# Performance work log

Hardware: AMD Instinct MI355X
Metric: run time of the kernel (lower is better)

## Reference

```python
"""Hybrid decoder trunk: 4 layers, YOCO-style dual path.

Layers 0..DEPTH//2-1 (mixer A): sandwich-normed token-mixing sub-layer with three
LongNet dilated sliding-window head groups plus 4 memory cross-attention heads,
then a sandwich-normed SwiGLU FFN.
After the last A layer (including its FFN) one RMSNorm + projection produces all
key/value-side tensors of native sparse attention (compressed-block K/V via a
block MLP, selection-branch K/V, window-branch K/V), shared by every B layer.
Layers DEPTH//2.. (mixer B): NSA heads (compressed, top-k selected, sliding
window, sigmoid-gated) plus 4 memory heads, then SwiGLU FFN, all sandwich-normed.
Inputs: x (BATCH, SEQ, D_MODEL), mem (BATCH, 256, D_MODEL), weights.
Output: (BATCH, SEQ, D_MODEL).
"""
import math
import jax, jax.numpy as jnp
from jax import lax

D_MODEL = 2048
BATCH = 4
SEQ = 2048
DEPTH = 4

HEAD_DIM = D_MODEL // 16
N_MEM = 256
MEM_HEADS = 4
DIL_GROUPS = ((128, 1), (512, 4), (2048, 16))
A_HEADS_PER_GROUP = D_MODEL // 256
A_BLOCK = 128
B_HEADS = 12
B_KV_GROUPS = 4
CMP_LEN = 32
CMP_STRIDE = 16
CMP_HIDDEN = 512
SLC_LEN = 64
SLC_TOPK = 16
SLC_Q_CHUNK = 16
SEL_FORCE = 1e4
WIN_LEN = 512
WIN_BLOCK = 128
D_FF = ((8 * D_MODEL // 3 + 255) // 256) * 256


def rmsnorm(x, g, eps=1e-6):
    xf = x.astype(jnp.float32)
    y = xf * lax.rsqrt(jnp.mean(xf * xf, axis=-1, keepdims=True) + eps)
    return (y * g.astype(jnp.float32)).astype(x.dtype)


def alibi_slopes(n):
    return 2.0 ** (-8.0 * jnp.arange(1, n + 1, dtype=jnp.float32) / n)


def masked_softmax(s, valid):
    """Softmax over last axis with mask; empty rows give zeros. Returns (p, lse)."""
    s = jnp.where(valid, s, -jnp.inf)
    m = jnp.max(s, axis=-1, keepdims=True)
    m = jnp.where(jnp.isfinite(m), m, 0.0)
    e = jnp.where(valid, jnp.exp(s - m), 0.0)
    den = jnp.maximum(jnp.sum(e, axis=-1, keepdims=True), 1e-30)
    return e / den, (m + jnp.log(den))[..., 0]


def banded_attention(q, k, v, slopes, max_dist, blk, pos_scale):
    """Causal banded attention: query t sees keys s with 0 <= t-s <= max_dist.
    q (B,L,H,D); k,v (B,L,G,D), H = G*r; ALiBi distance = (t-s)*pos_scale.
    Returns out (B,L,H,D), lse (B,L,H)."""
    B, L, H, D = q.shape
    G = k.shape[2]
    r = H // G
    nb = -(-L // blk)
    Lp = nb * blk
    n_prev = -(-max_dist // blk)
    qb = jnp.pad(q, ((0, 0), (0, Lp - L), (0, 0), (0, 0))).reshape(B, nb, blk, G, r, D)

    def band(t):
        t = jnp.pad(t, ((0, 0), (n_prev * blk, Lp - L), (0, 0), (0, 0)))
        t = t.reshape(B, nb + n_prev, blk, G, D)
        return jnp.concatenate([t[:, j:j + nb] for j in range(n_prev + 1)], axis=2)

    kb, vb = band(k), band(v)
    s = jnp.einsum('bnqgrd,bnkgd->bngrqk', qb, kb,
                   preferred_element_type=jnp.float32) / math.sqrt(D)
    qpos = jnp.arange(nb)[:, None] * blk + jnp.arange(blk)[None, :]
    kpos = jnp.arange(nb)[:, None] * blk + jnp.arange((n_prev + 1) * blk)[None, :] - n_prev * blk
    dist = qpos[:, :, None] - kpos[:, None, :]
    valid = (dist >= 0) & (dist <= max_dist) & (kpos[:, None, :] >= 0)
    bias = -slopes.reshape(1, G, r, 1, 1) * (dist * pos_scale).astype(jnp.float32)[:, None, None]
    p, lse = masked_softmax(s + bias, valid[:, None, None])
    o = jnp.einsum('bngrqk,bnkgd->bnqgrd', p.astype(v.dtype), vb).reshape(B, Lp, H, D)[:, :L]
    lse = lse.transpose(0, 1, 4, 2, 3).reshape(B, Lp, H)[:, :L]
    return o, lse


def dilated_attention(q, k, v):
    """LongNet mixture of dilations. q,k,v (B,S,3*Hg,D), group-major heads.
    Group g attends to distances 0,d,2d,..,w (keys gathered by stride d);
    head j of every group merged with weights softmax_g(lse). Returns (B,S,Hg,D)."""
    B, S, _, D = q.shape
    Hg = A_HEADS_PER_GROUP
    slopes = alibi_slopes(len(DIL_GROUPS) * Hg)
    outs, lses = [], []
    for gi, (w, d) in enumerate(DIL_GROUPS):
        sl = slice(gi * Hg, (gi + 1) * Hg)

        def to_cls(t):
            return t.reshape(B, S // d, d, Hg, D).transpose(0, 2, 1, 3, 4).reshape(B * d, S // d, Hg, D)

        o, lse = banded_attention(to_cls(q[:, :, sl]), to_cls(k[:, :, sl]), to_cls(v[:, :, sl]),
                                  slopes[sl], w // d, A_BLOCK, d)
        outs.append(o.reshape(B, d, S // d, Hg, D).transpose(0, 2, 1, 3, 4).reshape(B, S, Hg, D))
        lses.append(lse.reshape(B, d, S // d, Hg).transpose(0, 2, 1, 3).reshape(B, S, Hg))
    alpha = jax.nn.softmax(jnp.stack(lses, 0), axis=0)
    o = jnp.sum(alpha[..., None] * jnp.stack(outs, 0).astype(jnp.float32), axis=0)
    return o.astype(q.dtype)


def memory_attention(q, mem_n, w_kv):
    """q (B,S,MEM_HEADS,D) cross-attends the 256 memory tokens."""
    B, M, _ = mem_n.shape
    kv = (mem_n @ w_kv).reshape(B, M, 2, MEM_HEADS, HEAD_DIM)
    s = jnp.einsum('bshd,bmhd->bhsm', q, kv[:, :, 0],
                   preferred_element_type=jnp.float32) / math.sqrt(HEAD_DIM)
    p = jax.nn.softmax(s, axis=-1)
    return jnp.einsum('bhsm,bmhd->bshd', p.astype(q.dtype), kv[:, :, 1])


def compress_blocks(kr, pe, w1, w2):
    """kr (B,S,G,D) -> compressed tokens (B,N,G,D); MLP over each block of CMP_LEN
    keys (stride CMP_STRIDE) with intra-block position embedding pe (CMP_LEN,D)."""
    B, S, G, D = kr.shape
    n = (S - CMP_LEN) // CMP_STRIDE + 1
    idx = jnp.arange(n)[:, None] * CMP_STRIDE + jnp.arange(CMP_LEN)[None, :]
    blk = kr[:, idx] + pe[:, None, :].astype(kr.dtype)
    blk = blk.transpose(0, 1, 3, 2, 4).reshape(B, n, G, CMP_LEN * D)
    return jax.nn.gelu(blk @ w1) @ w2


def nsa_shared_kv(h, g, w, pe, wk1, wk2, wv1, wv2):
    """All key/value-side NSA tensors, computed once from the stream h."""
    B, S, _ = h.shape
    kv = (rmsnorm(h, g) @ w).reshape(B, S, 6, B_KV_GROUPS, HEAD_DIM)
    kc = compress_blocks(kv[:, :, 0], pe[0], wk1, wk2)
    vc = compress_blocks(kv[:, :, 1], pe[1], wv1, wv2)
    return kc, vc, kv[:, :, 2], kv[:, :, 3], kv[:, :, 4], kv[:, :, 5]


def selected_attention(qg, ks, vs, sel, slopes):
    """qg (B,S,G,r,D); ks,vs (B,S,G,D); sel (B,S,G,k) selected block ids."""
    B, S, G, r, D = qg.shape
    kk = sel.shape[-1]
    n_sel = S // SLC_LEN
    kb = ks.reshape(B, n_sel, SLC_LEN, G, D).transpose(0, 3, 1, 2, 4)
    vb = vs.reshape(B, n_sel, SLC_LEN, G, D).transpose(0, 3, 1, 2, 4)
    C = min(SLC_Q_CHUNK, S)
    nC = S // C
    q_ch = qg.reshape(B, nC, C, G, r, D).transpose(1, 0, 2, 3, 4, 5)
    s_ch = sel.reshape(B, nC, C, G, kk).transpose(1, 0, 2, 3, 4)
    t_ch = jnp.arange(S).reshape(nC, C)
    bi = jnp.arange(B)[:, None, None, None]
    gi = jnp.arange(G)[None, None, :, None]
    sl = slopes.reshape(G, r)

    def one(args):
        qc, sc, tc = args
        kg = kb[bi, gi, sc]
        vg = vb[bi, gi, sc]
        s = jnp.einsum('bcgrd,bcgkld->bcgrkl', qc, kg,
                       preferred_element_type=jnp.float32) / math.sqrt(D)
        kpos = sc[..., None] * SLC_LEN + jnp.arange(SLC_LEN)
        dist = tc[None, :, None, None, None] - kpos
        bias = -sl[None, None, :, :, None, None] * dist[:, :, :, None].astype(jnp.float32)
        p, _ = masked_softmax((s + bias).reshape(B, C, G, r, kk * SLC_LEN),
                              (dist >= 0).reshape(B, C, G, 1, kk * SLC_LEN))
        p = p.reshape(B, C, G, r, kk, SLC_LEN)
        return jnp.einsum('bcgrkl,bcgkld->bcgrd', p.astype(vg.dtype), vg)

    o = lax.map(one, (q_ch, s_ch, t_ch))
    return o.transpose(1, 0, 2, 3, 4, 5).reshape(B, S, G * r, D)


def nsa_attention(q, gates, shared):
    """q (B,S,H,D); gates (B,S,H,3) in (0,1). Returns (B,S,H,D)."""
    kc, vc, ks, vs, kw, vw = shared
    B, S, H, D = q.shape
    G = B_KV_GROUPS
    r = H // G
    slopes = alibi_slopes(H)
    sl = slopes.reshape(G, r)
    qg = q.reshape(B, S, G, r, D)
    t = jnp.arange(S)
    n_cmp = kc.shape[1]
    cend = jnp.arange(n_cmp) * CMP_STRIDE + CMP_LEN - 1
    dist_c = t[:, None] - cend[None, :]
    s = jnp.einsum('bsgrd,bngd->bsgrn', qg, kc,
                   preferred_element_type=jnp.float32) / math.sqrt(D)
    bias = -sl[None, :, :, None] * dist_c[:, None, None, :].astype(jnp.float32)
    p_c, _ = masked_softmax(s + bias, (dist_c >= 0)[:, None, None, :])
    o_cmp = jnp.einsum('bsgrn,bngd->bsgrd', p_c.astype(vc.dtype), vc).reshape(B, S, H, D)
    n_sel = S // SLC_LEN
    cs = jnp.arange(n_cmp) * CMP_STRIDE
    ss = jnp.arange(n_sel) * SLC_LEN
    ov = jnp.clip(jnp.minimum(cs[:, None] + CMP_LEN, ss[None, :] + SLC_LEN)
                  - jnp.maximum(cs[:, None], ss[None, :]), 0).astype(jnp.float32) / CMP_LEN
    imp = jnp.einsum('bsgrn,nj->bsgj', p_c, ov)
    jb = jnp.arange(n_sel)[None, :]
    cur = (t // SLC_LEN)[:, None]
    forced = (jb == 0) | (jb == cur) | (jb == cur - 1)
    imp = jnp.where(forced[:, None], SEL_FORCE, jnp.where((jb > cur)[:, None], -SEL_FORCE, imp))
    _, sel = lax.top_k(imp, min(SLC_TOPK, n_sel))
    o_slc = selected_attention(qg, ks, vs, sel, slopes)
    o_win, _ = banded_attention(q, kw, vw, slopes, WIN_LEN - 1, WIN_BLOCK, 1)
    o = (gates[..., 0:1] * o_cmp.astype(jnp.float32) + gates[..., 1:2] * o_slc.astype(jnp.float32)
         + gates[..., 2:3] * o_win.astype(jnp.float32))
    return o.astype(q.dtype)


def mixer_a(u, mem_n, w_in, w_mem_kv, w_out):
    B, S, _ = u.shape
    na = len(DIL_GROUPS) * A_HEADS_PER_GROUP
    proj = u @ w_in
    qkv = proj[..., :3 * na * HEAD_DIM].reshape(B, S, 3, na, HEAD_DIM)
    mq = proj[..., 3 * na * HEAD_DIM:].reshape(B, S, MEM_HEADS, HEAD_DIM)
    o_dil = dilated_attention(qkv[:, :, 0], qkv[:, :, 1], qkv[:, :, 2])
    o_mem = memory_attention(mq, mem_n, w_mem_kv)
    return jnp.concatenate([o_dil.reshape(B, S, -1), o_mem.reshape(B, S, -1)], axis=-1) @ w_out


def mixer_b(u, mem_n, shared, w_in, w_mem_kv, w_out):
    B, S, _ = u.shape
    qd = B_HEADS * HEAD_DIM
    proj = u @ w_in
    q = proj[..., :qd].reshape(B, S, B_HEADS, HEAD_DIM)
    gates = jax.nn.sigmoid(proj[..., qd:qd + 3 * B_HEADS].astype(jnp.float32)).reshape(B, S, B_HEADS, 3)
    mq = proj[..., qd + 3 * B_HEADS:].reshape(B, S, MEM_HEADS, HEAD_DIM)
    o_nsa = nsa_attention(q, gates, shared)
    o_mem = memory_attention(mq, mem_n, w_mem_kv)
    return jnp.concatenate([o_nsa.reshape(B, S, -1), o_mem.reshape(B, S, -1)], axis=-1) @ w_out


def swiglu(u, w_gu, w_down):
    gu = u @ w_gu
    return (jax.nn.silu(gu[..., :D_FF]) * gu[..., D_FF:]) @ w_down


def setup_inputs(seed: int = 0) -> dict:
    key = jax.random.key(seed)
    ks = jax.random.split(key, 17)
    n_a = DEPTH // 2
    n_b = DEPTH - n_a
    na = len(DIL_GROUPS) * A_HEADS_PER_GROUP
    a_cols = 3 * na * HEAD_DIM + MEM_HEADS * HEAD_DIM
    b_cols = B_HEADS * HEAD_DIM + 3 * B_HEADS + MEM_HEADS * HEAD_DIM
    a_out_in = A_HEADS_PER_GROUP * HEAD_DIM + MEM_HEADS * HEAD_DIM
    b_out_in = B_HEADS * HEAD_DIM + MEM_HEADS * HEAD_DIM
    f = jnp.float32

    def w(k, shape, fan_in):
        return jax.random.normal(k, shape, f) * fan_in ** -0.5

    return {
        "x": jax.random.normal(ks[0], (BATCH, SEQ, D_MODEL), f),
        "mem": jax.random.normal(ks[1], (BATCH, N_MEM, D_MODEL), f),
        "norm_g": 1.0 + 0.01 * jax.random.normal(ks[2], (DEPTH, 5, D_MODEL), f),
        "a_w_in": w(ks[3], (n_a, D_MODEL, a_cols), D_MODEL),
        "a_w_out": w(ks[4], (n_a, a_out_in, D_MODEL), a_out_in),
        "b_w_in": w(ks[5], (n_b, D_MODEL, b_cols), D_MODEL),
        "b_w_out": w(ks[6], (n_b, b_out_in, D_MODEL), b_out_in),
        "mem_w_kv": w(ks[7], (DEPTH, D_MODEL, 2 * MEM_HEADS * HEAD_DIM), D_MODEL),
        "ffn_w_gu": w(ks[8], (DEPTH, D_MODEL, 2 * D_FF), D_MODEL),
        "ffn_w_down": w(ks[9], (DEPTH, D_FF, D_MODEL), D_FF),
        "kv_norm_g": 1.0 + 0.01 * jax.random.normal(ks[10], (D_MODEL,), f),
        "kv_w": w(ks[11], (D_MODEL, 6 * B_KV_GROUPS * HEAD_DIM), D_MODEL),
        "cmp_pe": 0.02 * jax.random.normal(ks[12], (2, CMP_LEN, HEAD_DIM), f),
        "cmp_wk1": w(ks[13], (CMP_LEN * HEAD_DIM, CMP_HIDDEN), CMP_LEN * HEAD_DIM),
        "cmp_wk2": w(ks[14], (CMP_HIDDEN, HEAD_DIM), CMP_HIDDEN),
        "cmp_wv1": w(ks[15], (CMP_LEN * HEAD_DIM, CMP_HIDDEN), CMP_LEN * HEAD_DIM),
        "cmp_wv2": w(ks[16], (CMP_HIDDEN, HEAD_DIM), CMP_HIDDEN),
    }


def reference(x, mem, norm_g, a_w_in, a_w_out, b_w_in, b_w_out, mem_w_kv, ffn_w_gu,
              ffn_w_down, kv_norm_g, kv_w, cmp_pe, cmp_wk1, cmp_wk2, cmp_wv1, cmp_wv2):
    n_a = DEPTH // 2
    shared = None
    for l in range(DEPTH):
        g = norm_g[l]
        mem_n = rmsnorm(mem, g[4])
        u = rmsnorm(x, g[0])
        if l < n_a:
            o = mixer_a(u, mem_n, a_w_in[l], mem_w_kv[l], a_w_out[l])
        else:
            if l == n_a:
                shared = nsa_shared_kv(x, kv_norm_g, kv_w, cmp_pe, cmp_wk1, cmp_wk2, cmp_wv1, cmp_wv2)
            o = mixer_b(u, mem_n, shared, b_w_in[l - n_a], mem_w_kv[l], b_w_out[l - n_a])
        x = x + rmsnorm(o, g[1])
        x = x + rmsnorm(swiglu(rmsnorm(x, g[2]), ffn_w_gu[l], ffn_w_down[l]), g[3])
    return x
```

## Files before the change

### kernel.hip

```cpp
#include <hip/hip_runtime.h>
#include <hip/hip_cooperative_groups.h>
#include <cstdio>
#include <cstring>
namespace cg = cooperative_groups;
#define REP_P0 1
#define REP_GEMM 1
#define REP_ATT 1
#define REP_ATTA 1
#define REP_B1 1
#define REP_B2 1
#define REP_SYNC 1

#define LAS __attribute__((address_space(3)))
typedef unsigned short bf16_t;
typedef short bf16x8 __attribute__((ext_vector_type(8)));
typedef float f32x4 __attribute__((ext_vector_type(4)));
typedef float f32x2 __attribute__((ext_vector_type(2)));
typedef unsigned u32x4 __attribute__((ext_vector_type(4)));
typedef unsigned u32x2 __attribute__((ext_vector_type(2)));
typedef __bf16 bf16x2_t __attribute__((ext_vector_type(2)));

constexpr int D_MODEL = 2048, NTOK = 8192, SEQ = 2048, NBATCH = 4, DFF = 5632, HD = 128;
constexpr int A_COLS = 9728, B_COLS_SRC = 2084, B_COLS = 2304, NCMP = 127;
constexpr int NWAVES = 8, NTHREADS = 512;
constexpr int LDS_MAIN = 131072; constexpr int LDS_BYTES = LDS_MAIN + 64;

constexpr size_t SZ_WAIN = (size_t)A_COLS * 2048 * 2, SZ_WAOUT = (size_t)2048 * 1536 * 2, SZ_WBIN = (size_t)B_COLS * 2048 * 2, SZ_WBOUT = (size_t)2048 * 2048 * 2;
constexpr size_t SZ_WGU = (size_t)11264 * 2048 * 2, SZ_WDOWN = (size_t)2048 * 5632 * 2, SZ_WC1 = (size_t)512 * 4096 * 2, SZ_WC2 = (size_t)256 * 512 * 2;
constexpr size_t WS_WAIN = 0;
constexpr size_t WS_WAOUT = WS_WAIN + 2 * SZ_WAIN;
constexpr size_t WS_WBIN = WS_WAOUT + 2 * SZ_WAOUT;
constexpr size_t WS_WBOUT = WS_WBIN + 2 * SZ_WBIN;
constexpr size_t WS_WMEM = WS_WBOUT + 2 * SZ_WBOUT;
constexpr size_t WS_WGU = WS_WMEM + (size_t)4096 * 2048 * 2;
constexpr size_t WS_WDOWN = WS_WGU + 4 * SZ_WGU;
constexpr size_t WS_WKV = WS_WDOWN + 4 * SZ_WDOWN;
constexpr size_t WS_WC1 = WS_WKV + (size_t)3072 * 2048 * 2;
constexpr size_t WS_WC2 = WS_WC1 + 2 * SZ_WC1;
constexpr size_t WS_PROJ = WS_WC2 + 2 * SZ_WC2;
constexpr size_t WS_OBUF = WS_PROJ + (size_t)NTOK * A_COLS * 2;
constexpr size_t WS_XH = WS_OBUF + (size_t)NTOK * 2048 * 4;
constexpr size_t WS_CAT = WS_XH + (size_t)NTOK * 2048 * 2;
constexpr size_t WS_KVS = WS_CAT + (size_t)NTOK * 2048 * 2;
constexpr size_t WS_MEMKV = WS_KVS + (size_t)NTOK * 3072 * 2;
constexpr size_t WS_MEMHAT = WS_MEMKV + (size_t)1024 * 4096 * 2;
constexpr size_t WS_HID = WS_MEMHAT + (size_t)1024 * 2048 * 2;
constexpr size_t WS_KCV = WS_HID + (size_t)2 * 2048 * 512 * 2;
constexpr size_t WS_SEL = WS_KCV + (size_t)2 * 2048 * 256 * 2;
constexpr size_t WS_BAR = WS_SEL + (size_t)NTOK * 4 * 4;
constexpr size_t WS_BAR_BYTES = 16384;
constexpr size_t WS_END = WS_BAR + WS_BAR_BYTES;

#define LDS_WAIT() asm volatile("s_waitcnt lgkmcnt(0)" ::: "memory")
__device__ __forceinline__ unsigned f2bf(float f) { unsigned u = __builtin_bit_cast(unsigned, f); return (u + 0x7fffu + ((u >> 16) & 1u)) >> 16; }
__device__ __forceinline__ unsigned pk2(float lo, float hi) { const f32x2 v = {lo, hi}; return __builtin_bit_cast(unsigned, __builtin_convertvector(v, bf16x2_t)); }
__device__ __forceinline__ float bflo(unsigned w) { return __builtin_bit_cast(float, w << 16); }
__device__ __forceinline__ float bfhi(unsigned w) { return __builtin_bit_cast(float, w & 0xffff0000u); }
__device__ __forceinline__ float wave_sum(float v) {
#pragma unroll
    for (int o = 1; o < 64; o <<= 1) v += __shfl_xor(v, o);
    return v;
}
__device__ __forceinline__ float wave_max(float v) {
#pragma unroll
    for (int o = 1; o < 64; o <<= 1) v = fmaxf(v, __shfl_xor(v, o));
    return v;
}


#define XB_TMO      128
#define XB_XCNT(j)  (256  + 64 * (j))
#define XB_XSUB(j)  (1280 + 64 * (j))
#define XB_XGEN(j)  (2304 + 64 * (j))
#define XB_TOP      3328
#define XB_TOPGEN   3392
#define XCD_BAR_WORDS 3456
#define XB_SPIN_CAP (1u << 18)
__device__ __forceinline__ unsigned xb_ld(unsigned* p)              { return __hip_atomic_load(p, __ATOMIC_RELAXED, __HIP_MEMORY_SCOPE_AGENT); }
__device__ __forceinline__ unsigned xb_add(unsigned* p, unsigned v) { return __hip_atomic_fetch_add(p, v, __ATOMIC_RELAXED, __HIP_MEMORY_SCOPE_AGENT); }
__device__ __forceinline__ unsigned xb_xcc_id() { return (unsigned)__builtin_amdgcn_s_getreg((3 << 11) | 20) & 0xFu; }
#define XB_SPIN(cond, bar) do { unsigned _sp = 0; while (cond) { __builtin_amdgcn_s_sleep(1); \
    if ((++_sp & 255u) == 0u) { if (xb_ld(&(bar)[XB_TMO])) break; if (_sp > XB_SPIN_CAP) { atomicAdd(&(bar)[XB_TMO], 1u); break; } } } } while (0)
struct XcdBarrier { unsigned* bar; unsigned x; volatile LAS unsigned* st; };
__device__ __forceinline__ XcdBarrier xcd_barrier_post(unsigned* bar, volatile LAS unsigned* st) {
    XcdBarrier b; b.bar = bar; b.x = xb_xcc_id(); b.st = st;
    if (threadIdx.x == 0) (void)xb_add(&bar[XB_XCNT(b.x)], 1u);
    return b;
}
__device__ __forceinline__ void xcd_barrier_complete(unsigned* bar, unsigned x, unsigned& nloc, unsigned& nx) {
    const unsigned G = gridDim.x * gridDim.y * gridDim.z;
    unsigned sum, cnt, mine, sp = 0u;
    for (;;) {
        sum = 0u; cnt = 0u; mine = 0u;
#pragma unroll
        for (unsigned j = 0; j < 16; ++j) { const unsigned c = xb_ld(&bar[XB_XCNT(j)]); sum += c; cnt += (c > 0u) ? 1u : 0u; mine = (j == x) ? c : mine; }
        if (sum == G) break;
        __builtin_amdgcn_s_sleep(1);
        if ((++sp & 255u) == 0u) { if (xb_ld(&bar[XB_TMO])) break; if (sp > XB_SPIN_CAP) { atomicAdd(&bar[XB_TMO], 1u); break; } }
    }
    nloc = mine > 0u ? mine : 1u; nx = cnt > 0u ? cnt : 1u;
}
__device__ __forceinline__ void xcd_barrier(const XcdBarrier& b) {
    asm volatile("s_waitcnt vmcnt(0)" ::: "memory");
    __syncthreads();
    if (threadIdx.x == 0) {
        unsigned* bar = b.bar;
        __builtin_amdgcn_s_waitcnt(0);
        unsigned nloc = b.st[0], nx = b.st[1];
        if (nloc == 0u) { xcd_barrier_complete(bar, b.x, nloc, nx); b.st[0] = nloc; b.st[1] = nx; }
        const unsigned old = xb_add(&bar[XB_XSUB(b.x)], 1u);
        const unsigned gen = old / nloc;
        if (old + 1u == (gen + 1u) * nloc) {
            __builtin_amdgcn_fence(__ATOMIC_RELEASE, "agent");
            asm volatile("s_waitcnt vmcnt(0)" ::: "memory");
            const unsigned og = xb_add(&bar[XB_TOP], 1u);
            const unsigned tg = og / nx;
            if (og + 1u == (tg + 1u) * nx) xb_add(&bar[XB_TOPGEN], 1u);
            else XB_SPIN(xb_ld(&bar[XB_TOPGEN]) == tg, bar);
            __builtin_amdgcn_fence(__ATOMIC_ACQUIRE, "agent");
            xb_add(&bar[XB_XGEN(b.x)], 1u);
            asm volatile("s_waitcnt vmcnt(0)" ::: "memory");
        } else {
            XB_SPIN(xb_ld(&bar[XB_XGEN(b.x)]) == gen, bar);
            __builtin_amdgcn_fence(__ATOMIC_ACQUIRE, "agent");
            asm volatile("s_waitcnt vmcnt(0)" ::: "memory");
        }
    }
    __syncthreads();
}

namespace pg8 {
constexpr int BM = 256, BK = 64, HALF = 128, HTB = HALF * BK * 2, STAGE_BYTES = 8 * HTB, NXCD = 8, WGM = 8;
__device__ __forceinline__ int lds_byte(int r, int c) { const int st = (r >> 4) * 2 + (c >> 5), rr = r & 15, cc = c & 31, ob = rr * 64 + cc * 2; return st * 1024 + (ob ^ (((ob >> 9) & 1) << 5)); }
__device__ __forceinline__ void stage_rc(int b, int& R, int& C) { const int st = b / 1024, sb = b % 1024, swz = sb ^ (((sb >> 9) & 1) << 5); R = (st >> 1) * 16 + swz / 64; C = (st & 1) * 32 + (swz % 64) / 2; }
__device__ __forceinline__ int perm32(int rho) { const int n = rho >> 4, i = rho & 15; return 8 * (i >> 2) + 4 * n + (i & 3); }
struct Unit { int pm, pn; };
struct Gemm { const bf16_t* A; const bf16_t* Bt; int M, N, K; };
struct StaticOrder {
    int nM, nN, nwg, G, c;
    __device__ void init(int M, int N, int G_, int c_) { nM = M / BM; nN = N / BM; nwg = nM * nN; G = G_; c = c_; }
    __device__ bool next(int i, Unit& u) const {
        const long L = (long)i * G + c; if (L >= nwg) return false;
        int wgid = (int)L; { const int q = nwg / NXCD, r = nwg % NXCD, xcd = wgid % NXCD, off = wgid / NXCD; wgid = (xcd < r ? xcd * (q + 1) : r * (q + 1) + (xcd - r) * q) + off; }
        const int nig = WGM * nN, gid = wgid / nig, fm = gid * WGM, gsz = (nM - fm) < WGM ? (nM - fm) : WGM;
        u.pm = fm + ((wgid % nig) % gsz); u.pn = (wgid % nig) / gsz; return true;
    }
    __device__ __forceinline__ void a_ready(const Unit&) const {}
    __device__ __forceinline__ void done(const Unit&) const {}
};
__device__ __forceinline__ unsigned cvt_pk_bf16(float lo, float hi) { const f32x2 v = {lo, hi}; return __builtin_bit_cast(unsigned, __builtin_convertvector(v, bf16x2_t)); }

struct EpiF32 {
    static constexpr bool PERM = false;
    float* C; int ldc;
    __device__ __forceinline__ void operator()(const f32x4 (&acc)[2][2][4][2], const Unit& u, int wr, int wc, int fr, int fq) const {
        const int row0 = u.pm * BM + wr * 64 + fr, col0 = u.pn * BM + wc * 32 + 4 * fq;
#pragma unroll
        for (int ai = 0; ai < 2; ++ai)
#pragma unroll
            for (int m = 0; m < 4; ++m) { float* rowp = C + (size_t)(row0 + ai * HALF + m * 16) * ldc + col0;
#pragma unroll
                for (int bj = 0; bj < 2; ++bj)
#pragma unroll
                    for (int n = 0; n < 2; ++n) *(f32x4*)(rowp + bj * HALF + n * 16) = acc[ai][bj][m][n]; }
    }
};
__device__ __forceinline__ float gelu_tanh(float x) { const float t = 1.5957691216f * (x + 0.044715f * x * x * x); return x / (1.0f + __expf(-t)); }
template <int ACT  > struct EpiBf16 {
    static constexpr bool PERM = true;
    bf16_t* O; int ldc;
    int hm_heads, seq_shift;
    __device__ __forceinline__ void operator()(const f32x4 (&acc)[2][2][4][2], const Unit& u, int wr, int wc, int fr, int fq) const {
        const int row0 = u.pm * BM + wr * 64 + fr, col0 = u.pn * BM + wc * 32 + 8 * fq;
#pragma unroll
        for (int ai = 0; ai < 2; ++ai)
#pragma unroll
            for (int m = 0; m < 4; ++m) { const int row = row0 + ai * HALF + m * 16;
#pragma unroll
                for (int bj = 0; bj < 2; ++bj) { f32x4 v0 = acc[ai][bj][m][0], v1 = acc[ai][bj][m][1];
                    if (ACT == 1) {
#pragma unroll
                        for (int j = 0; j < 4; ++j) { v0[j] = gelu_tanh(v0[j]); v1[j] = gelu_tanh(v1[j]); } }
                    u32x4 w; w.x = cvt_pk_bf16(v0[0], v0[1]); w.y = cvt_pk_bf16(v0[2], v0[3]); w.z = cvt_pk_bf16(v1[0], v1[1]); w.w = cvt_pk_bf16(v1[2], v1[3]);
                    bf16_t* dst;
                    if (hm_heads > 0) { const int col = col0 + bj * HALF, b = row >> seq_shift, sq = row & ((1 << seq_shift) - 1);
                        dst = O + ((((size_t)(b * hm_heads + (col >> 7))) << seq_shift) + sq) * 128 + (col & 127); }
                    else dst = O + (size_t)row * ldc + col0 + bj * HALF;
                    *(u32x4*)dst = w; } }
    }
};
struct EpiSwiGLU {
    static constexpr bool PERM = true;
    bf16_t* O; int ldc;
    __device__ __forceinline__ void operator()(const f32x4 (&acc)[2][2][4][2], const Unit& u, int wr, int wc, int fr, int fq) const {
        const int row0 = u.pm * BM + wr * 64 + fr, col0 = u.pn * HALF + wc * 32 + 8 * fq;
#pragma unroll
        for (int ai = 0; ai < 2; ++ai)
#pragma unroll
            for (int m = 0; m < 4; ++m) { bf16_t* rowp = O + (size_t)(row0 + ai * HALF + m * 16) * ldc + col0;
                f32x4 v0, v1;
#pragma unroll
                for (int j = 0; j < 4; ++j) { const float g0 = acc[ai][0][m][0][j], g1 = acc[ai][0][m][1][j];
                    v0[j] = g0 / (1.0f + __expf(-g0)) * acc[ai][1][m][0][j]; v1[j] = g1 / (1.0f + __expf(-g1)) * acc[ai][1][m][1][j]; }
                u32x4 w; w.x = cvt_pk_bf16(v0[0], v0[1]); w.y = cvt_pk_bf16(v0[2], v0[3]); w.z = cvt_pk_bf16(v1[0], v1[1]); w.w = cvt_pk_bf16(v1[2], v1[3]);
                *(u32x4*)rowp = w; }
    }
};

template <class Epi, class Sched>
__device__ __forceinline__ void gemm_phase(LAS unsigned char* lds, const Gemm g, const Sched& S, const Epi& E) {
    int tid_ = threadIdx.x; asm volatile("" : "+v"(tid_));
    const int tid = tid_, wid = __builtin_amdgcn_readfirstlane(tid >> 6), lane = tid & 63, wr = wid >> 2, wc = wid & 3, fr = lane & 15, fq = lane >> 4;
    const int K = g.K, nt = K / BK;
    unsigned voffA[2], voffB[2];
#pragma unroll
    for (int i = 0; i < 2; ++i) { int R, C; stage_rc(tid * 16 + i * 8192, R, C); const int Rb = Epi::PERM ? ((R & ~31) + perm32(R & 31)) : R;
        voffA[i] = (unsigned)(R * K + C) * 2u; voffB[i] = (unsigned)(Rb * K + C) * 2u; }
    const size_t kstep = (size_t)(BK * 2);
    const size_t hstep = (size_t)HALF * K * 2;
    const size_t tstep = 2 * hstep;
    const unsigned ldsw = (unsigned)wid * 1024u;
    const int aoff = lds_byte(wr * 64 + fr, fq * 8), boff = lds_byte(wc * 32 + fr, fq * 8);
#define PG8_SA(b, h) (((b) * 2 + (h)) * HTB)
#define PG8_SB(b, h) ((4 + (b) * 2 + (h)) * HTB)
#define PG8_STAGE(bufoff, gbase, voff) do { _Pragma("unroll") for (int _i = 0; _i < 2; ++_i) \
        __builtin_amdgcn_global_load_lds((const unsigned*)((const char*)(gbase) + (voff)[_i]), (LAS unsigned*)(lds + (bufoff) + ldsw + _i * 8192), 16, 0, 0); } while (0)
#define PG8_LDA(dst, b, h) do { _Pragma("unroll") for (int m = 0; m < 4; ++m) _Pragma("unroll") for (int k = 0; k < 2; ++k) dst[m][k] = *(const LAS bf16x8*)(lds + PG8_SA(b, h) + aoff + m * 2048 + k * 1024); } while (0)
#define PG8_LDB(dst, b, h) do { _Pragma("unroll") for (int n = 0; n < 2; ++n) _Pragma("unroll") for (int k = 0; k < 2; ++k) dst[n][k] = *(const LAS bf16x8*)(lds + PG8_SB(b, h) + boff + n * 2048 + k * 1024); } while (0)
#define PG8_MMA(ai, bj, At, Bt) do { __builtin_amdgcn_s_setprio(1); _Pragma("unroll") for (int m = 0; m < 4; ++m) _Pragma("unroll") for (int n = 0; n < 2; ++n) _Pragma("unroll") for (int k = 0; k < 2; ++k) \
        acc[ai][bj][m][n] = __builtin_amdgcn_mfma_f32_16x16x32_bf16(Bt[n][k], At[m][k], acc[ai][bj][m][n], 0, 0, 0); __builtin_amdgcn_s_setprio(0); } while (0)
#define PG8_WAIT_V(n) asm volatile("s_waitcnt vmcnt(" #n ")" ::: "memory")
#define PG8_WAIT_L(n) asm volatile("s_waitcnt lgkmcnt(" #n ")" ::: "memory")
#define PG8_BAR __builtin_amdgcn_s_barrier()
#define PG8_SCHED __builtin_amdgcn_sched_barrier(0)
    Unit cur, nxt; int ui = 0;
    if (!S.next(0, cur)) return;
    f32x4 acc[2][2][4][2];
#pragma unroll
    for (int a = 0; a < 2; ++a)
#pragma unroll
        for (int b = 0; b < 2; ++b)
#pragma unroll
            for (int m = 0; m < 4; ++m)
#pragma unroll
                for (int n = 0; n < 2; ++n) acc[a][b][m][n] = (f32x4){0.f, 0.f, 0.f, 0.f};
    bf16x8 At[4][2], B0[2][2], B1[2][2];
    const char* cA = (const char*)g.A + (size_t)cur.pm * tstep; const char* cB = (const char*)g.Bt + (size_t)cur.pn * tstep;
    S.a_ready(cur);
    PG8_STAGE(PG8_SB(0, 0), cB, voffB); PG8_STAGE(PG8_SA(0, 0), cA, voffA); PG8_STAGE(PG8_SB(0, 1), cB + hstep, voffB); PG8_STAGE(PG8_SA(0, 1), cA + hstep, voffA);
    if (wr == 1) PG8_BAR;
    PG8_WAIT_V(4); PG8_BAR;
    PG8_STAGE(PG8_SB(1, 0), cB + kstep, voffB); PG8_STAGE(PG8_SA(1, 0), cA + kstep, voffA); PG8_STAGE(PG8_SB(1, 1), cB + hstep + kstep, voffB);
    PG8_WAIT_V(6); PG8_BAR;
    for (;;) {
        const bool has_next = S.next(ui + 1, nxt);
        const char* nA = has_next ? (const char*)g.A + (size_t)nxt.pm * tstep : cA; const char* nB = has_next ? (const char*)g.Bt + (size_t)nxt.pn * tstep : cB;
        for (int t = 0; t < nt; t += 2) {
            const bool last = (t == nt - 2);
            const char* a1 = cA + (size_t)(t + 1) * kstep;
            const char* a2 = last ? nA : cA + (size_t)(t + 2) * kstep; const char* b2 = last ? nB : cB + (size_t)(t + 2) * kstep;
            const char* a3 = a2 + kstep; const char* b3 = b2 + kstep;
            if (last && has_next) S.a_ready(nxt);
            PG8_LDB(B0, 0, 0); PG8_SCHED; PG8_LDA(At, 0, 0); PG8_STAGE(PG8_SA(1, 1), a1 + hstep, voffA);
            PG8_WAIT_L(8); PG8_BAR; PG8_WAIT_L(0); PG8_MMA(0, 0, At, B0); PG8_BAR; PG8_SCHED;
            PG8_LDB(B1, 0, 1); PG8_STAGE(PG8_SB(0, 0), b2, voffB);
            PG8_BAR; PG8_WAIT_L(0); PG8_MMA(0, 1, At, B1); PG8_BAR;
            PG8_LDA(At, 0, 1); PG8_STAGE(PG8_SA(0, 0), a2, voffA);
            PG8_BAR; PG8_WAIT_L(0); PG8_MMA(1, 0, At, B0); PG8_BAR; PG8_SCHED;
            PG8_STAGE(PG8_SB(0, 1), b2 + hstep, voffB);
            PG8_WAIT_V(6); PG8_BAR; PG8_MMA(1, 1, At, B1); PG8_BAR;
            PG8_LDB(B0, 1, 0); PG8_SCHED; PG8_LDA(At, 1, 0); PG8_STAGE(PG8_SA(0, 1), a2 + hstep, voffA);
            PG8_WAIT_L(8); PG8_BAR; PG8_WAIT_L(0); PG8_MMA(0, 0, At, B0); PG8_BAR; PG8_SCHED;
            PG8_LDB(B1, 1, 1); PG8_STAGE(PG8_SB(1, 0), b3, voffB);
            PG8_BAR; PG8_WAIT_L(0); PG8_MMA(0, 1, At, B1); PG8_BAR;
            PG8_LDA(At, 1, 1); PG8_STAGE(PG8_SA(1, 0), a3, voffA);
            PG8_BAR; PG8_WAIT_L(0); PG8_MMA(1, 0, At, B0); PG8_BAR; PG8_SCHED;
            PG8_STAGE(PG8_SB(1, 1), b3 + hstep, voffB);
            PG8_WAIT_V(6); PG8_BAR; PG8_MMA(1, 1, At, B1); PG8_BAR;
        }
        E(acc, cur, wr, wc, fr, fq); S.done(cur);
        if (!has_next) break;
#pragma unroll
        for (int a = 0; a < 2; ++a)
#pragma unroll
            for (int b = 0; b < 2; ++b)
#pragma unroll
                for (int m = 0; m < 4; ++m)
#pragma unroll
                    for (int n = 0; n < 2; ++n) acc[a][b][m][n] = (f32x4){0.f, 0.f, 0.f, 0.f};
        cur = nxt; cA = nA; cB = nB; ++ui;
    }
    PG8_WAIT_V(0);
    if (wr == 0) PG8_BAR;
    PG8_BAR;
#undef PG8_SA
#undef PG8_SB
#undef PG8_STAGE
#undef PG8_LDA
#undef PG8_LDB
#undef PG8_MMA
#undef PG8_WAIT_V
#undef PG8_WAIT_L
#undef PG8_BAR
#undef PG8_SCHED
}
}

struct JobDesc { unsigned long long in_off, dst_off; int in_idx, gain_idx, gain_off, ldw, col0, ncols, K, nrows, mode, pad; };
constexpr int MAXJOBS = 32;
struct Params { const float* in[17]; float* out; unsigned char* ws; JobDesc jobs[MAXJOBS]; int njobs, pad; };
enum { I_X = 0, I_MEM, I_NORMG, I_AWIN, I_AWOUT, I_BWIN, I_BWOUT, I_MEMWKV, I_WGU, I_WDOWN, I_KVNG, I_KVW, I_PE, I_WK1, I_WK2, I_WV1, I_WV2 };

struct ConvJob { const float* W; const float* gain; bf16_t* dst; int ldw, col0, ncols, K, nrows, mode; };
__device__ __forceinline__ bool conv_get(const Params& p, int j, ConvJob& J) {
    if (j >= p.njobs) return false;
    const JobDesc& d = p.jobs[j];
    J.W = p.in[d.in_idx] + d.in_off; J.gain = d.gain_idx >= 0 ? p.in[d.gain_idx] + d.gain_off : nullptr; J.dst = (bf16_t*)(p.ws + d.dst_off);
    J.ldw = d.ldw; J.col0 = d.col0; J.ncols = d.ncols; J.K = d.K; J.nrows = d.nrows; J.mode = d.mode;
    return true;
}
__device__ __forceinline__ void conv_load(const ConvJob& J, int it, int nblk, int lane, f32x4 (&v)[16]) {
    const int kb = it / nblk, nb = it - kb * nblk, k0 = 64 * kb, n = 64 * nb + 4 * (lane & 15), kr = lane >> 4;
    const bool ok = n < J.ncols;
    const int sc = J.mode == 1 ? (((n >> 7) & 1) * 5632 + (n >> 8) * 128 + (n & 127)) : (J.col0 + n);
    const float* src = J.W + (size_t)(k0 + kr) * J.ldw + sc;
#pragma unroll
    for (int i = 0; i < 16; ++i) v[i] = ok ? *(const f32x4*)(src + (size_t)(4 * i) * J.ldw) : (f32x4){0.f, 0.f, 0.f, 0.f};
}
__device__ __forceinline__ void conv_emit(const ConvJob& J, LAS float* scr, int it, int nblk, int lane, const f32x4 (&cur)[16]) {
    const int c4 = lane & 15, kr = lane >> 4, nb8 = lane >> 3, c = lane & 7;
    const int kb = it / nblk, nb = it - kb * nblk, k0 = 64 * kb, n0 = 64 * nb;
#pragma unroll
    for (int i = 0; i < 16; ++i) *(LAS f32x4*)(scr + (kr + 4 * i) * 64 + ((c4 ^ (i >> 1)) << 2)) = cur[i];
    LDS_WAIT();
    f32x4 g0 = {1.f, 1.f, 1.f, 1.f}, g1 = {1.f, 1.f, 1.f, 1.f};
    if (J.gain) { g0 = *(const f32x4*)(J.gain + k0 + 8 * c); g1 = *(const f32x4*)(J.gain + k0 + 8 * c + 4); }
#pragma unroll
    for (int j = 0; j < 8; ++j) { const int n = nb8 + 8 * j; const LAS float* t = scr + (8 * c) * 64 + ((((n >> 2) ^ c) << 2) | (n & 3));
        u32x4 o; o.x = pk2(t[0 * 64] * g0[0], t[1 * 64] * g0[1]); o.y = pk2(t[2 * 64] * g0[2], t[3 * 64] * g0[3]); o.z = pk2(t[4 * 64] * g1[0], t[5 * 64] * g1[1]); o.w = pk2(t[6 * 64] * g1[2], t[7 * 64] * g1[3]);
        *(u32x4*)(J.dst + (size_t)(n0 + n) * J.K + k0 + 8 * c) = o; }
    LDS_WAIT();
}
__device__ __forceinline__ void conv_run(const ConvJob& J, LAS float* scr, int gw, int ngw, int lane) {
    const int nblk = J.nrows / 64, kblk = J.K / 64, items = nblk * kblk;
    f32x4 bufA[16], bufB[16];
    int it = gw;
    if (it < items) conv_load(J, it, nblk, lane, bufA);
    while (it < items) {
        if (it + ngw < items) conv_load(J, it + ngw, nblk, lane, bufB);
        conv_emit(J, scr, it, nblk, lane, bufA);
        it += ngw; if (it >= items) break;
        if (it + ngw < items) conv_load(J, it + ngw, nblk, lane, bufA);
        conv_emit(J, scr, it, nblk, lane, bufB);
        it += ngw;
    }
}

__device__ __forceinline__ void rms_row(const float* xrow, bf16_t* orow, float* copy, int lane) {
    const f32x4* xr = (const f32x4*)xrow + lane;
    f32x4 v[8]; float s = 0.f;
#pragma unroll
    for (int j = 0; j < 8; ++j) { v[j] = xr[64 * j]; s += (v[j].x * v[j].x + v[j].y * v[j].y) + (v[j].z * v[j].z + v[j].w * v[j].w); }
    const float rs = rsqrtf(wave_sum(s) * (1.f / 2048.f) + 1e-6f);
    u32x2* o8 = (u32x2*)orow + lane;
#pragma unroll
    for (int j = 0; j < 8; ++j) { u32x2 w; w.x = pk2(v[j].x * rs, v[j].y * rs); w.y = pk2(v[j].z * rs, v[j].w * rs); o8[64 * j] = w; }
    if (copy) { f32x4* c4 = (f32x4*)copy + lane;
#pragma unroll
        for (int j = 0; j < 8; ++j) c4[64 * j] = v[j]; }
}
__device__ __forceinline__ void rowop_row(float* xrow, const bf16_t* orow, const float* gain, bf16_t* hrow, int lane) {
    const u32x2* o2 = (const u32x2*)orow + lane; f32x4* x4 = (f32x4*)xrow + lane; const f32x4* g4 = (const f32x4*)gain + lane;
    f32x4 o[8]; float s = 0.f;
#pragma unroll
    for (int j = 0; j < 8; ++j) { const u32x2 w = o2[64 * j]; o[j] = (f32x4){bflo(w.x), bfhi(w.x), bflo(w.y), bfhi(w.y)}; s += (o[j].x * o[j].x + o[j].y * o[j].y) + (o[j].z * o[j].z + o[j].w * o[j].w); }
    const float rs = rsqrtf(wave_sum(s) * (1.f / 2048.f) + 1e-6f);
    float s2 = 0.f;
#pragma unroll
    for (int j = 0; j < 8; ++j) { const f32x4 g = g4[64 * j]; f32x4 x = x4[64 * j]; x = x + o[j] * rs * g; x4[64 * j] = x; o[j] = x; s2 += (x.x * x.x + x.y * x.y) + (x.z * x.z + x.w * x.w); }
    const float rs2 = rsqrtf(wave_sum(s2) * (1.f / 2048.f) + 1e-6f);
    u32x2* o8 = (u32x2*)hrow + lane;
#pragma unroll
    for (int j = 0; j < 8; ++j) { u32x2 w; w.x = pk2(o[j].x * rs2, o[j].y * rs2); w.y = pk2(o[j].z * rs2, o[j].w * rs2); o8[64 * j] = w; }
}

typedef short s16x4 __attribute__((ext_vector_type(4)));
constexpr int AT_ROWB = 272, AT_TILEB = 64 * AT_ROWB, AT_STAGEB = 2 * AT_TILEB;
constexpr int AT_AUX = 2 * AT_STAGEB;
constexpr float SCALE2 = 0.12751743f;
constexpr float LOG2E = 1.4426950408889634f, LN2 = 0.6931471805599453f;
struct AttnArgs {
    const bf16_t* q; size_t qstride;
    const bf16_t* k; const bf16_t* v; size_t kvstride;
    unsigned tilemask;
    int nkeys, qpos0, kmul, maxdist;
    float slope2;
};
__device__ __forceinline__ void at_gload(const AttnArgs& A, int kt, int tid, u32x4 (&kr)[2], u32x4 (&vr)[2]) {
#pragma unroll
    for (int i = 0; i < 2; ++i) { const int id = tid + 512 * i, row = id >> 4, c16 = id & 15; const size_t off = (size_t)(64 * kt + row) * A.kvstride + 8 * c16;
        kr[i] = *(const u32x4*)(A.k + off); vr[i] = *(const u32x4*)(A.v + off); }
}
__device__ __forceinline__ void at_lstore(LAS unsigned char* st, int tid, const u32x4 (&kr)[2], const u32x4 (&vr)[2]) {
#pragma unroll
    for (int i = 0; i < 2; ++i) { const int id = tid + 512 * i, row = id >> 4, c16 = id & 15;
        *(LAS u32x4*)(st + row * AT_ROWB + c16 * 16) = kr[i];
        const int prow = (row & ~12) | (((row >> 2) & 1) << 3) | (((row >> 3) & 1) << 2), swz = ((prow & 3) << 2) | ((prow >> 2) & 3);
        *(LAS u32x4*)(st + AT_TILEB + prow * 256 + ((c16 ^ swz) << 4)) = vr[i]; }
}
__device__ __forceinline__ bf16x8 pack8(const f32x4& a, const f32x4& b) {
    u32x4 w; w.x = pg8::cvt_pk_bf16(a[0], a[1]); w.y = pg8::cvt_pk_bf16(a[2], a[3]); w.z = pg8::cvt_pk_bf16(b[0], b[1]); w.w = pg8::cvt_pk_bf16(b[2], b[3]);
    return __builtin_bit_cast(bf16x8, w);
}
__device__ __forceinline__ bf16x8 tr_pair(const LAS unsigned char* p0, const LAS unsigned char* p1) {
    const s16x4 lo = __builtin_amdgcn_ds_read_tr16_b64_v4i16((LAS s16x4*)p0), hi = __builtin_amdgcn_ds_read_tr16_b64_v4i16((LAS s16x4*)p1);
    return __builtin_shufflevector(lo, hi, 0, 1, 2, 3, 4, 5, 6, 7);
}
template <bool USE_SEL>
__device__ __forceinline__ void attn_core(LAS unsigned char* lds, const AttnArgs& A, unsigned selmask, int tid, f32x4 (&o)[8], float& m, float& l) {
    const int lane = tid & 63, wave = __builtin_amdgcn_readfirstlane(tid >> 6), fr = lane & 15, fq = lane >> 4, row = wave * 16 + fr, qpos = A.qpos0 + row;
    bf16x8 qf[4];
    { const bf16_t* qp = A.q + (size_t)row * A.qstride + 8 * fq;
#pragma unroll
      for (int dc = 0; dc < 4; ++dc) qf[dc] = *(const bf16x8*)(qp + 32 * dc); }
    m = -INFINITY; l = 0.f;
#pragma unroll
    for (int db = 0; db < 8; ++db) o[db] = (f32x4){0.f, 0.f, 0.f, 0.f};
    unsigned tm = A.tilemask;
    if (tm == 0u) return;
    const int wq0 = A.qpos0 + 16 * wave;
    const bool nomask = A.kmul == 0;
    auto tile = [&](const int kt, const LAS unsigned char* st) {
        const int dlo = wq0 - 64 * kt - 63, dhi = wq0 + 15 - 64 * kt;
        const bool tsel = USE_SEL ? (((selmask >> kt) & 1u) != 0u) : true;
        if (!nomask && (dhi < 0 || dlo > A.maxdist || (USE_SEL && !__any(tsel)))) return;
        const bool interior = nomask || (dlo >= 0 && dhi <= A.maxdist && (!USE_SEL || __all(tsel)));
        f32x4 s[4];
        { const LAS unsigned char* kbase = st + fr * AT_ROWB + fq * 16;
#pragma unroll
          for (int kb = 0; kb < 4; ++kb) { s[kb] = (f32x4){0.f, 0.f, 0.f, 0.f};
#pragma unroll
              for (int dc = 0; dc < 4; ++dc) { const bf16x8 kf = *(const LAS bf16x8*)(kbase + kb * 16 * AT_ROWB + dc * 64); s[kb] = __builtin_amdgcn_mfma_f32_16x16x32_bf16(kf, qf[dc], s[kb], 0, 0, 0); } } }
        const int vq = fr >> 2, vp = fr & 3, vS = (vq << 2) | (2 * (fq & 1) + (fq >> 1)), vx0 = ((vp >> 1) ^ vS) & 1, vS14 = vS & 14;
        const LAS unsigned char* vbase = st + AT_TILEB + 256 * (8 * (fq & 1) + 4 * (fq >> 1) + vq) + 8 * (vp & 1);
        bf16x8 vf0[8];
#pragma unroll
        for (int db = 0; db < 8; ++db) { const int co = (((2 * db) ^ vS14) | vx0) << 4; vf0[db] = tr_pair(vbase + co, vbase + 16 * 256 + co); }
        const int D0 = (USE_SEL && !tsel) ? -(1 << 30) : (qpos - 64 * kt - 4 * fq);
        const float B0 = nomask ? 0.f : -A.slope2 * (float)(qpos - 64 * kt - 4 * fq);
        float tmax = -INFINITY;
        if (interior) {
#pragma unroll
            for (int kb = 0; kb < 4; ++kb)
#pragma unroll
                for (int e = 0; e < 4; ++e) { const float x = fmaf(s[kb][e], SCALE2, fmaf(A.slope2, (float)(16 * kb + e), B0)); s[kb][e] = x; tmax = fmaxf(tmax, x); }
        } else {
#pragma unroll
            for (int kb = 0; kb < 4; ++kb)
#pragma unroll
                for (int e = 0; e < 4; ++e) { const bool valid = (unsigned)(D0 - (16 * kb + e)) <= (unsigned)A.maxdist;
                    const float x = valid ? fmaf(s[kb][e], SCALE2, fmaf(A.slope2, (float)(16 * kb + e), B0)) : -INFINITY; s[kb][e] = x; tmax = fmaxf(tmax, x); }
        }
        tmax = fmaxf(tmax, __shfl_xor(tmax, 16)); tmax = fmaxf(tmax, __shfl_xor(tmax, 32));
        const float mnew = fmaxf(m, tmax), muse = (mnew == -INFINITY) ? 0.f : mnew;
        if (!__all(mnew == m)) {
            const float alpha = __builtin_amdgcn_exp2f(m - muse);
            l *= alpha;
#pragma unroll
            for (int db = 0; db < 8; ++db) o[db] *= alpha;
        }
        m = mnew;
#pragma unroll
        for (int kb = 0; kb < 4; ++kb)
#pragma unroll
            for (int e = 0; e < 4; ++e) { const float pv = __builtin_amdgcn_exp2f(s[kb][e] - muse); s[kb][e] = pv; l += pv; }
        bf16x8 vf1[8];
#pragma unroll
        for (int db = 0; db < 8; ++db) { const int co = (((2 * db) ^ vS14) | vx0) << 4; vf1[db] = tr_pair(vbase + 32 * 256 + co, vbase + 48 * 256 + co); }
        const bf16x8 pf0 = pack8(s[0], s[1]), pf1 = pack8(s[2], s[3]);
#pragma unroll
        for (int db = 0; db < 8; ++db) o[db] = __builtin_amdgcn_mfma_f32_16x16x32_bf16(vf0[db], pf0, o[db], 0, 0, 0);
#pragma unroll
        for (int db = 0; db < 8; ++db) o[db] = __builtin_amdgcn_mfma_f32_16x16x32_bf16(vf1[db], pf1, o[db], 0, 0, 0);
    };
    u32x4 krA[2], vrA[2], krB[2], vrB[2];
    int k0 = 31 - __builtin_clz(tm); tm &= ~(1u << k0);
    int k1 = -1; if (tm) { k1 = 31 - __builtin_clz(tm); tm &= ~(1u << k1); }
    at_gload(A, k0, tid, krA, vrA); if (k1 >= 0) at_gload(A, k1, tid, krB, vrB);
    at_lstore(lds, tid, krA, vrA); __syncthreads();
    for (;;) {
        int k2 = -1; if (tm) { k2 = 31 - __builtin_clz(tm); tm &= ~(1u << k2); }
        if (k2 >= 0) at_gload(A, k2, tid, krA, vrA);
        tile(k0, lds);
        if (k1 >= 0) at_lstore(lds + AT_STAGEB, tid, krB, vrB);
        __syncthreads();
        if (k1 < 0) break;
        int k3 = -1; if (tm) { k3 = 31 - __builtin_clz(tm); tm &= ~(1u << k3); }
        if (k3 >= 0) at_gload(A, k3, tid, krB, vrB);
        tile(k1, lds + AT_STAGEB);
        if (k2 >= 0) at_lstore(lds, tid, krA, vrA);
        __syncthreads();
        if (k2 < 0) break;
        k0 = k2; k1 = k3;
    }
    l += __shfl_xor(l, 16); l += __shfl_xor(l, 32);
}
__device__ __forceinline__ void at_store_o(bf16_t* orow, const f32x4 (&o)[8], float inv, int fq) {
#pragma unroll
    for (int db = 0; db < 8; ++db) { u32x2 w; w.x = pg8::cvt_pk_bf16(o[db][0] * inv, o[db][1] * inv); w.y = pg8::cvt_pk_bf16(o[db][2] * inv, o[db][3] * inv); *(u32x2*)(orow + 16 * db + 4 * fq) = w; }
}
__device__ __forceinline__ void mem_attn_wg(LAS unsigned char* lds, const bf16_t* proj, int nh, int mq0, const bf16_t* memkv, int l, bf16_t* cat, int ldc, int memoff, int b, int h, int qb, int tid_) {
    int tid = tid_; asm volatile("" : "+v"(tid));
    const int t0 = b * SEQ + qb * 128;
    AttnArgs A; A.q = proj + ((size_t)(b * nh + mq0 + h) * SEQ + qb * 128) * HD; A.qstride = HD; A.k = memkv + (size_t)(b * 32 + l * 8 + h) * 256 * HD; A.v = A.k + (size_t)4 * 256 * HD; A.kvstride = HD;
    A.tilemask = 0xFu; A.nkeys = 256; A.qpos0 = 1 << 20; A.kmul = 0; A.maxdist = 0x7fffffff; A.slope2 = 0.f;
    f32x4 o[8]; float m, lsum; attn_core<false>(lds, A, 0u, tid, o, m, lsum);
    const int lane = tid & 63, row = (tid >> 6) * 16 + (lane & 15);
    at_store_o(cat + (size_t)(t0 + row) * ldc + memoff + h * HD, o, 1.0f / fmaxf(lsum, 1e-30f), lane >> 4);
}
__device__ __forceinline__ void dil_attn_wg(LAS unsigned char* lds, const bf16_t* proj, bf16_t* og, float* lse, int b, int hh, int x, int tid_) {
    int tid = tid_; asm volatile("" : "+v"(tid));
    const int gi = hh >> 3, j = hh & 7, d = gi == 0 ? 1 : (gi == 1 ? 4 : 16), nqb = 16 / d, r = x / nqb, qb = x % nqb, c0 = qb * 128, L = SEQ / d;
    const float slope = exp2f(-8.0f * (float)(hh + 1) / 24.0f);
    AttnArgs A; A.q = proj + ((size_t)(b * 76 + hh) * SEQ + c0 * d + r) * HD; A.qstride = (size_t)d * HD;
    A.k = proj + ((size_t)(b * 76 + 24 + hh) * SEQ + r) * HD; A.v = A.k + (size_t)24 * SEQ * HD; A.kvstride = (size_t)d * HD;
    const int ktc = c0 >> 6; A.tilemask = (ktc >= 2 ? (0xFu << (ktc - 2)) : 0x3u); A.nkeys = L; A.qpos0 = c0; A.kmul = 1; A.maxdist = 128; A.slope2 = slope * (float)d * LOG2E;
    f32x4 o[8]; float m, lsum; attn_core<false>(lds, A, 0u, tid, o, m, lsum);
    const int lane = tid & 63, fr = lane & 15, fq = lane >> 4, row = (tid >> 6) * 16 + fr;
    const size_t t = (size_t)b * SEQ + (size_t)(c0 + row) * d + r;
    at_store_o(og + ((size_t)gi * NTOK + t) * 1024 + j * HD, o, 1.0f / fmaxf(lsum, 1e-30f), fq);
    if (fq == 0) lse[((size_t)gi * NTOK + t) * 8 + j] = m * LN2 + __logf(fmaxf(lsum, 1e-30f));
}
__device__ __forceinline__ void cmp_sel_wg(LAS unsigned char* lds, const bf16_t* proj, const bf16_t* kc, const bf16_t* vc, bf16_t* ocmp, unsigned* sel, int b, int g, int qb, int tid_) {
    int tid = tid_; asm volatile("" : "+v"(tid));
    const int lane = tid & 63, wave = tid >> 6, fr = lane & 15, fq = lane >> 4, row = wave * 16 + fr, t0 = b * SEQ + qb * 128, spos_ = qb * 128 + row, cur = spos_ >> 6;
#pragma unroll
    for (int i = 0; i < 4; ++i) { const int id = tid + 512 * i, n = id >> 4, c16 = id & 15; const size_t off = ((size_t)(b * NCMP + n) * 4 + g) * 256 + 8 * c16;
        *(LAS u32x4*)(lds + n * AT_ROWB + c16 * 16) = *(const u32x4*)(kc + off); *(LAS u32x4*)(lds + 2 * AT_TILEB + n * AT_ROWB + c16 * 16) = *(const u32x4*)(vc + off); }
    __syncthreads();
    float imp[8];
#pragma unroll
    for (int kb = 0; kb < 8; ++kb) imp[kb] = 0.f;
    for (int r = 0; r < 3; ++r) {
        const int h = 3 * g + r; const float slope2 = exp2f(-8.0f * (float)(h + 1) / 12.0f) * LOG2E;
        int z = 0; asm volatile("" : "+v"(z));
        const int spos = spos_ + z;
        bf16x8 qf[4];
        { const bf16_t* qp = proj + ((size_t)(b * 18 + h) * SEQ + qb * 128 + row) * HD + 8 * fq;
#pragma unroll
          for (int dc = 0; dc < 4; ++dc) qf[dc] = *(const bf16x8*)(qp + 32 * dc); }
        f32x4 s[8];
        { const LAS unsigned char* kbase = lds + fr * AT_ROWB + fq * 16 + z;
#pragma unroll
          for (int kb = 0; kb < 8; ++kb) { s[kb] = (f32x4){0.f, 0.f, 0.f, 0.f};
#pragma unroll
              for (int dc = 0; dc < 4; ++dc) { const bf16x8 kf = *(const LAS bf16x8*)(kbase + kb * 16 * AT_ROWB + dc * 64); s[kb] = __builtin_amdgcn_mfma_f32_16x16x32_bf16(kf, qf[dc], s[kb], 0, 0, 0); } } }
        float tmax = -INFINITY;
#pragma unroll
        for (int kb = 0; kb < 8; ++kb)
#pragma unroll
            for (int e = 0; e < 4; ++e) { const int n = 16 * kb + 4 * fq + e, dist = spos - (16 * n + 31); const bool valid = (dist >= 0) && (n < NCMP);
                const float x = valid ? (s[kb][e] * SCALE2 - slope2 * (float)dist) : -INFINITY; s[kb][e] = x; tmax = fmaxf(tmax, x); }
        tmax = fmaxf(tmax, __shfl_xor(tmax, 16)); tmax = fmaxf(tmax, __shfl_xor(tmax, 32));
        const float muse = (tmax == -INFINITY) ? 0.f : tmax;
        float lsum = 0.f;
#pragma unroll
        for (int kb = 0; kb < 8; ++kb)
#pragma unroll
            for (int e = 0; e < 4; ++e) { const float pv = __builtin_amdgcn_exp2f(s[kb][e] - muse); s[kb][e] = pv; lsum += pv; }
        lsum += __shfl_xor(lsum, 16); lsum += __shfl_xor(lsum, 32);
        const float inv = 1.0f / fmaxf(lsum, 1e-30f);
#pragma unroll
        for (int kb = 0; kb < 8; ++kb) s[kb] *= inv;
#pragma unroll
        for (int kb = 0; kb < 8; ++kb) { const float t1 = __shfl(s[kb][3], (lane - 16) & 63); const float t0v = kb > 0 ? __shfl(s[kb > 0 ? kb - 1 : 0][3], (lane - 16) & 63) : 0.f;
            imp[kb] += s[kb][0] + s[kb][1] + s[kb][2] + 0.5f * s[kb][3] + 0.5f * (fq == 0 ? t0v : t1); }
        f32x4 o[8];
#pragma unroll
        for (int db = 0; db < 8; ++db) o[db] = (f32x4){0.f, 0.f, 0.f, 0.f};
        { const LAS unsigned char* vbase = lds + 2 * AT_TILEB + (4 * fq + (fr >> 2)) * AT_ROWB + 8 * (fr & 3);
#pragma unroll
          for (int c = 0; c < 4; ++c) { const bf16x8 pf = pack8(s[2 * c], s[2 * c + 1]);
#pragma unroll
              for (int db = 0; db < 8; ++db) { const bf16x8 vf = tr_pair(vbase + c * 32 * AT_ROWB + db * 32, vbase + c * 32 * AT_ROWB + 16 * AT_ROWB + db * 32);
                  o[db] = __builtin_amdgcn_mfma_f32_16x16x32_bf16(vf, pf, o[db], 0, 0, 0); } } }
        at_store_o(ocmp + (size_t)(t0 + row) * 1536 + h * HD, o, 1.0f, fq);
    }
    LAS float* rk = (LAS float*)(lds + AT_AUX + wave * 2048) + fr * 32;
    float mine[8];
#pragma unroll
    for (int kb = 0; kb < 8; ++kb) { const int j = 4 * kb + fq; const bool forced = (j == 0) || (j == cur) || (j == cur - 1);
        mine[kb] = forced ? 1e4f : (j > cur ? -1e4f : imp[kb]); rk[j] = mine[kb]; }
    LDS_WAIT();
    int rank[8];
#pragma unroll
    for (int kb = 0; kb < 8; ++kb) rank[kb] = 0;
#pragma unroll
    for (int j4 = 0; j4 < 8; ++j4) { const f32x4 v = *(const LAS f32x4*)(rk + 4 * j4);
#pragma unroll
        for (int e = 0; e < 4; ++e) { const int jj = 4 * j4 + e;
#pragma unroll
            for (int kb = 0; kb < 8; ++kb) { const int j = 4 * kb + fq; rank[kb] += (v[e] > mine[kb] || (v[e] == mine[kb] && jj < j)) ? 1 : 0; } } }
    unsigned bits = 0u;
#pragma unroll
    for (int kb = 0; kb < 8; ++kb) { const int j = 4 * kb + fq; if (rank[kb] < 16 && j <= cur) bits |= 1u << j; }
    bits |= __shfl_xor(bits, 16); bits |= __shfl_xor(bits, 32);
    if (fq == 0) sel[(size_t)(t0 + row) * 4 + g] = bits;
    __syncthreads();
}
__device__ __forceinline__ void nsa_attn_wg(LAS unsigned char* lds, const bf16_t* proj, const bf16_t* kvs, const unsigned* sel, const bf16_t* ocmp, bf16_t* cat, int b, int h, int qb, int tid_) {
    int tid = tid_; asm volatile("" : "+v"(tid));
    const int lane = tid & 63, wave = tid >> 6, fr = lane & 15, fq = lane >> 4, row = wave * 16 + fr, g = h / 3, t0 = b * SEQ + qb * 128;
    const float slope2 = exp2f(-8.0f * (float)(h + 1) / 12.0f) * LOG2E;
    const unsigned selmask = sel[(size_t)(t0 + row) * 4 + g];
    unsigned um = selmask;
#pragma unroll
    for (int o_ = 1; o_ < 64; o_ <<= 1) um |= __shfl_xor(um, o_);
    LAS unsigned* wgw = (LAS unsigned*)(lds + AT_AUX + 8 * 2048);
    if (lane == 0) wgw[wave] = um;
    __syncthreads();
    um = wgw[0] | wgw[1] | wgw[2] | wgw[3] | wgw[4] | wgw[5] | wgw[6] | wgw[7];
    um = __builtin_amdgcn_readfirstlane(um);
    AttnArgs A; A.q = proj + ((size_t)(b * 18 + h) * SEQ + qb * 128) * HD; A.qstride = HD; A.kvstride = HD; A.nkeys = SEQ; A.qpos0 = qb * 128; A.kmul = 1; A.slope2 = slope2;
    const bf16_t* kvb = kvs + (size_t)(b * 24 + g) * SEQ * HD;
    constexpr size_t KIND = (size_t)4 * SEQ * HD;
    A.k = kvb + 2 * KIND; A.v = kvb + 3 * KIND; A.maxdist = 0x7fffffff; A.tilemask = um & (0xffffffffu >> (31 - (2 * qb + 1)));
    f32x4 os[8]; float m, lsum; attn_core<true>(lds, A, selmask, tid, os, m, lsum);
    { const float inv = 1.0f / fmaxf(lsum, 1e-30f);
#pragma unroll
      for (int db = 0; db < 8; ++db) os[db] *= inv; }
    A.k = kvb + 4 * KIND; A.v = kvb + 5 * KIND; A.maxdist = 511;
    { const int k0 = 2 * qb - 8 < 0 ? 0 : 2 * qb - 8, k1 = 2 * qb + 1; A.tilemask = (0xffffffffu >> (31 - k1)) & (0xffffffffu << k0); }
    f32x4 ow[8]; attn_core<false>(lds, A, 0u, tid, ow, m, lsum);
    const float invw = 1.0f / fmaxf(lsum, 1e-30f);
    const bf16_t* gp = proj + ((size_t)(b * 18 + 16) * SEQ + qb * 128 + row) * HD + h * 3;
    const float g0 = 1.0f / (1.0f + __expf(-bflo((unsigned)gp[0]))), g1 = 1.0f / (1.0f + __expf(-bflo((unsigned)gp[1]))), g2 = invw / (1.0f + __expf(-bflo((unsigned)gp[2])));
    bf16_t* orow = cat + (size_t)(t0 + row) * 2048 + h * HD + 4 * fq; const bf16_t* crow = ocmp + (size_t)(t0 + row) * 1536 + h * HD + 4 * fq;
#pragma unroll
    for (int db = 0; db < 8; ++db) { const u32x2 c = *(const u32x2*)(crow + 16 * db);
        const float r0 = g0 * bflo(c.x) + g1 * os[db][0] + g2 * ow[db][0], r1 = g0 * bfhi(c.x) + g1 * os[db][1] + g2 * ow[db][1];
        const float r2 = g0 * bflo(c.y) + g1 * os[db][2] + g2 * ow[db][2], r3 = g0 * bfhi(c.y) + g1 * os[db][3] + g2 * ow[db][3];
        u32x2 w; w.x = pg8::cvt_pk_bf16(r0, r1); w.y = pg8::cvt_pk_bf16(r2, r3); *(u32x2*)(orow + 16 * db) = w; }
}

__device__ __forceinline__ int opq_tid() { int t = threadIdx.x; asm volatile("" : "+v"(t)); return t; }
__global__ void __launch_bounds__(NTHREADS, 2) mega_fwd(Params p) {
    extern __shared__ __attribute__((aligned(16))) unsigned char lds_raw[];
    LAS unsigned char* lds = (LAS unsigned char*)lds_raw;
    cg::grid_group grid = cg::this_grid();
    const int tid = threadIdx.x, lane = tid & 63, wave = __builtin_amdgcn_readfirstlane(tid >> 6);
    const int G = gridDim.x, bid = blockIdx.x;
    volatile LAS unsigned* bst = (volatile LAS unsigned*)(lds + LDS_MAIN);
    if (tid < 2) bst[tid] = 0u;
    __syncthreads();
    const XcdBarrier gbar = xcd_barrier_post((unsigned*)(p.ws + WS_BAR), bst);
    grid.sync();
    const int gw = bid * NWAVES + wave, ngw = G * NWAVES;
    unsigned char* ws = p.ws;
    float* X = p.out;
    bf16_t* XH = (bf16_t*)(ws + WS_XH); bf16_t* PROJ = (bf16_t*)(ws + WS_PROJ); float* OBUF = (float*)(ws + WS_OBUF);
    bf16_t* CAT = (bf16_t*)(ws + WS_CAT); bf16_t* KVS = (bf16_t*)(ws + WS_KVS); bf16_t* MEMKV = (bf16_t*)(ws + WS_MEMKV); bf16_t* MEMHAT = (bf16_t*)(ws + WS_MEMHAT);
    bf16_t* OG = (bf16_t*)(ws + WS_KVS); float* LSE = (float*)(ws + WS_HID); unsigned* SEL = (unsigned*)(ws + WS_SEL);
    bf16_t* OCMP = (bf16_t*)(ws + WS_OBUF);
    bf16_t* OBF = (bf16_t*)(ws + WS_OBUF + (size_t)NTOK * 2048 * 2);
    bf16_t* HID = (bf16_t*)(ws + WS_HID); bf16_t* KCV = (bf16_t*)(ws + WS_KCV); bf16_t* BLK = (bf16_t*)(ws + WS_OBUF);
    LAS float* wscr = (LAS float*)(lds + wave * 16384);

    for (int rep_ = 0; rep_ < REP_P0; ++rep_) {
        ConvJob J;
        for (int j = 0; conv_get(p, j, J); ++j) conv_run(J, wscr, gw, ngw, lane);
        for (int m = gw; m < 1024; m += ngw) rms_row(p.in[I_MEM] + (size_t)m * 2048, MEMHAT + (size_t)m * 2048, nullptr, lane);
        for (int m = gw; m < NTOK; m += ngw) rms_row(p.in[I_X] + (size_t)m * 2048, XH + (size_t)m * 2048, X + (size_t)m * 2048, lane);
    }
    for (int rs_ = 0; rs_ < REP_SYNC; ++rs_) xcd_barrier(gbar);

    for (int l = 0; l < 4; ++l) {
        const bool isA = l < 2;
        for (int jb = 0; jb < 3; ++jb) {
            pg8::Gemm g; bf16_t* O; int ldc; int c = bid; int hm = 0, ssh = 11;
            if (jb == 0) { g.A = XH; g.M = NTOK; g.K = 2048;
                if (isA) { g.Bt = (const bf16_t*)(ws + WS_WAIN + l * SZ_WAIN); g.N = A_COLS; O = PROJ; ldc = A_COLS; hm = 76; }
                else { g.Bt = (const bf16_t*)(ws + WS_WBIN + (l - 2) * SZ_WBIN); g.N = B_COLS; O = PROJ; ldc = B_COLS; hm = 18; } }
            else if (jb == 1) { if (l != 0) continue; g.A = MEMHAT; g.Bt = (const bf16_t*)(ws + WS_WMEM); g.M = 1024; g.N = 4096; g.K = 2048; O = MEMKV; ldc = 4096; c = (bid + 64) % G; hm = 32; ssh = 8; }
            else { if (l != 2) continue; g.A = XH; g.Bt = (const bf16_t*)(ws + WS_WKV); g.M = NTOK; g.N = 3072; g.K = 2048; O = KVS; ldc = 3072; hm = 24; }
            pg8::StaticOrder S; S.init(g.M, g.N, G, c);
            pg8::EpiBf16<0> E{O, ldc, hm, ssh};
            for (int rep_ = 0; rep_ < REP_GEMM; ++rep_) pg8::gemm_phase(lds, g, S, E);
        }
        for (int rs_ = 0; rs_ < REP_SYNC; ++rs_) xcd_barrier(gbar);
        if (l == 2) {
            const int lane = opq_tid() & 63;
            for (int it = gw; it < 2 * 2048; it += ngw) {
                const int w = it >> 11, row = it & 2047; bf16_t* dst = BLK + ((size_t)w * 2048 + row) * 4096;
                if (row < NBATCH * NCMP * 4) { const int gg = row & 3, bn = row >> 2, bb = bn / NCMP, n = bn % NCMP;
                    const bf16_t* src = KVS + ((size_t)(bb * 24 + w * 4 + gg) * SEQ + 16 * n) * HD; const float* pe = p.in[I_PE] + w * 32 * HD;
                    for (int ll = 0; ll < 32; ++ll) { const unsigned v = *(const unsigned*)(src + (size_t)ll * HD + 2 * lane); const f32x2 e = *(const f32x2*)(pe + ll * HD + 2 * lane);
                        *(unsigned*)(dst + ll * HD + 2 * lane) = pk2(bflo(v) + e.x, bfhi(v) + e.y); } }
                else { for (int ll = 0; ll < 32; ++ll) *(unsigned*)(dst + ll * HD + 2 * lane) = 0u; }
            }
            for (int rs_ = 0; rs_ < REP_SYNC; ++rs_) xcd_barrier(gbar);
            for (int w = 0; w < 2; ++w) { pg8::Gemm g{BLK + (size_t)w * 2048 * 4096, (const bf16_t*)(ws + WS_WC1 + w * SZ_WC1), 2048, 512, 4096};
                pg8::StaticOrder S; S.init(2048, 512, G, (bid + 128 * w) % G); pg8::EpiBf16<1> E{HID + (size_t)w * 2048 * 512, 512, 0, 11}; for (int rep_ = 0; rep_ < REP_GEMM; ++rep_) pg8::gemm_phase(lds, g, S, E); }
            for (int rs_ = 0; rs_ < REP_SYNC; ++rs_) xcd_barrier(gbar);
            for (int w = 0; w < 2; ++w) { pg8::Gemm g{HID + (size_t)w * 2048 * 512, (const bf16_t*)(ws + WS_WC2 + w * SZ_WC2), 2048, 256, 512};
                pg8::StaticOrder S; S.init(2048, 256, G, (bid + 128 * w) % G); pg8::EpiBf16<0> E{KCV + (size_t)w * 2048 * 256, 256, 0, 11}; for (int rep_ = 0; rep_ < REP_GEMM; ++rep_) pg8::gemm_phase(lds, g, S, E); }
            for (int rs_ = 0; rs_ < REP_SYNC; ++rs_) xcd_barrier(gbar);
        }
        if (isA) {
            for (int rep_ = 0; rep_ < REP_ATT * REP_ATTA; ++rep_)
            for (int it = bid; it < 1792; it += G) {
                if (it < 1536) { const int x = it & 15, bh = it >> 4; dil_attn_wg(lds, PROJ, OG, LSE, bh / 24, bh % 24, x, opq_tid()); }
                else { const int u = it - 1536; mem_attn_wg(lds, PROJ, 76, 72, MEMKV, l, CAT, 1536, 1024, u >> 6, (u >> 4) & 3, u & 15, opq_tid()); }
            }
            for (int rs_ = 0; rs_ < REP_SYNC; ++rs_) xcd_barrier(gbar);
            for (int rep_ = 0; rep_ < REP_ATT; ++rep_)
            for (int it = bid * NTHREADS + opq_tid(); it < NTOK * 8 * 16; it += G * NTHREADS) { const int c8 = it & 15, tj = it >> 4;
                const float l0 = LSE[tj], l1 = LSE[(size_t)NTOK * 8 + tj], l2 = LSE[(size_t)2 * NTOK * 8 + tj], mx = fmaxf(l0, fmaxf(l1, l2));
                float e0 = __expf(l0 - mx), e1 = __expf(l1 - mx), e2 = __expf(l2 - mx); const float inv = 1.0f / (e0 + e1 + e2); e0 *= inv; e1 *= inv; e2 *= inv;
                const u32x4 a = *(const u32x4*)(OG + (size_t)tj * 128 + 8 * c8), bq = *(const u32x4*)(OG + ((size_t)NTOK * 8 + tj) * 128 + 8 * c8), cq = *(const u32x4*)(OG + ((size_t)2 * NTOK * 8 + tj) * 128 + 8 * c8);
                u32x4 w;
                w.x = pk2(e0 * bflo(a.x) + e1 * bflo(bq.x) + e2 * bflo(cq.x), e0 * bfhi(a.x) + e1 * bfhi(bq.x) + e2 * bfhi(cq.x));
                w.y = pk2(e0 * bflo(a.y) + e1 * bflo(bq.y) + e2 * bflo(cq.y), e0 * bfhi(a.y) + e1 * bfhi(bq.y) + e2 * bfhi(cq.y));
                w.z = pk2(e0 * bflo(a.z) + e1 * bflo(bq.z) + e2 * bflo(cq.z), e0 * bfhi(a.z) + e1 * bfhi(bq.z) + e2 * bfhi(cq.z));
                w.w = pk2(e0 * bflo(a.w) + e1 * bflo(bq.w) + e2 * bflo(cq.w), e0 * bfhi(a.w) + e1 * bfhi(bq.w) + e2 * bfhi(cq.w));
                const int t = tj >> 3, j = tj & 7;
                *(u32x4*)(CAT + (size_t)t * 1536 + j * HD + 8 * c8) = w; }
        } else {
            for (int rep_ = 0; rep_ < REP_ATT * REP_B1; ++rep_)
            for (int it = bid; it < 256; it += G) cmp_sel_wg(lds, PROJ, KCV, KCV + (size_t)2048 * 256, OCMP, SEL, it >> 6, (it >> 4) & 3, it & 15, opq_tid());
            for (int rs_ = 0; rs_ < REP_SYNC; ++rs_) xcd_barrier(gbar);
            for (int rep_ = 0; rep_ < REP_ATT * REP_B2; ++rep_)
            for (int kq = bid; kq < 1024; kq += G) {
                const int rnd = kq >> 8, pos = kq & 255, it = rnd * 256 + ((rnd & 1) ? (255 - pos) : pos);
                if (it < 768) { const int qb = 15 - it / 48, bh = it % 48; nsa_attn_wg(lds, PROJ, KVS, SEL, OCMP, CAT, bh / 12, bh % 12, qb, opq_tid()); }
                else { const int u = it - 768; mem_attn_wg(lds, PROJ, 18, 12, MEMKV, l, CAT, 2048, 1536, u >> 6, (u >> 4) & 3, u & 15, opq_tid()); }
            }
        }
        for (int rs_ = 0; rs_ < REP_SYNC; ++rs_) xcd_barrier(gbar);
        for (int hf = 0; hf < 2; ++hf) {
            if (hf == 1) { pg8::Gemm g{XH, (const bf16_t*)(ws + WS_WGU + l * SZ_WGU), NTOK, 11264, 2048}; pg8::StaticOrder S; S.init(NTOK, 11264, G, bid);
                pg8::EpiSwiGLU E{PROJ, DFF}; for (int rep_ = 0; rep_ < REP_GEMM; ++rep_) pg8::gemm_phase(lds, g, S, E); for (int rs_ = 0; rs_ < REP_SYNC; ++rs_) xcd_barrier(gbar); }
            { pg8::Gemm g; g.M = NTOK; g.N = 2048;
              if (hf == 0) { g.A = CAT; g.K = isA ? 1536 : 2048; g.Bt = isA ? (const bf16_t*)(ws + WS_WAOUT + l * SZ_WAOUT) : (const bf16_t*)(ws + WS_WBOUT + (l - 2) * SZ_WBOUT); }
              else { g.A = PROJ; g.K = DFF; g.Bt = (const bf16_t*)(ws + WS_WDOWN + l * SZ_WDOWN); }
              pg8::StaticOrder S; S.init(NTOK, 2048, G, bid); pg8::EpiBf16<0> E{OBF, 2048, 0, 11}; for (int rep_ = 0; rep_ < REP_GEMM; ++rep_) pg8::gemm_phase(lds, g, S, E); }
            for (int rs_ = 0; rs_ < REP_SYNC; ++rs_) xcd_barrier(gbar);
            const float* gain = p.in[I_NORMG] + (l * 5 + (hf == 0 ? 1 : 3)) * 2048;
            for (int m = gw; m < NTOK; m += ngw) rowop_row(X + (size_t)m * 2048, OBF + (size_t)m * 2048, gain, XH + (size_t)m * 2048, opq_tid() & 63);
            for (int rs_ = 0; rs_ < REP_SYNC; ++rs_) xcd_barrier(gbar);
        }
    }
}

extern "C" void kernel_launch(void* const* d_in, const int* in_sizes, int n_in, void* d_out, int out_size, void* d_ws, size_t ws_size, hipStream_t stream) {
    static int grid_blocks = 0;
    if (grid_blocks == 0) {
        if (n_in != 17 || ws_size < WS_END) { fprintf(stderr, "kernel_launch: unexpected n_in %d or ws_size %zu (< %zu)\n", n_in, ws_size, (size_t)WS_END); grid_blocks = -1; return; }
        int dev = 0, cus = 0, per_cu = 0;
        hipGetDevice(&dev);
        hipDeviceGetAttribute(&cus, hipDeviceAttributeMultiprocessorCount, dev);
        hipFuncSetAttribute((const void*)mega_fwd, hipFuncAttributeMaxDynamicSharedMemorySize, LDS_BYTES);
        hipOccupancyMaxActiveBlocksPerMultiprocessor(&per_cu, (const void*)mega_fwd, NTHREADS, LDS_BYTES);
        if (per_cu < 1) per_cu = 1;
        if (per_cu > 1) per_cu = 1;
        grid_blocks = cus * per_cu;
        (void)hipGetLastError();
    }
    if (grid_blocks < 0) return;
    static Params p;
    memset(&p, 0, sizeof(p));
    for (int i = 0; i < 17; ++i) p.in[i] = (const float*)d_in[i];
    p.out = (float*)d_out; p.ws = (unsigned char*)d_ws;
    {
        int n = 0;
        auto add = [&](int in_idx, size_t in_off, int gain_idx, int gain_off, size_t dst_off, int ldw, int col0, int ncols, int K, int nrows, int mode) {
            JobDesc& d = p.jobs[n++]; d.in_idx = in_idx; d.in_off = in_off; d.gain_idx = gain_idx; d.gain_off = gain_off; d.dst_off = dst_off; d.ldw = ldw; d.col0 = col0; d.ncols = ncols; d.K = K; d.nrows = nrows; d.mode = mode; d.pad = 0; };
        for (int l = 0; l < 4; ++l) add(I_WGU, (size_t)l * 2048 * 11264, I_NORMG, (l * 5 + 2) * 2048, WS_WGU + l * SZ_WGU, 11264, 0, 11264, 2048, 11264, 1);
        for (int l = 0; l < 4; ++l) add(I_WDOWN, (size_t)l * 5632 * 2048, -1, 0, WS_WDOWN + l * SZ_WDOWN, 2048, 0, 2048, 5632, 2048, 0);
        for (int l = 0; l < 2; ++l) add(I_AWIN, (size_t)l * 2048 * A_COLS, I_NORMG, (l * 5 + 0) * 2048, WS_WAIN + l * SZ_WAIN, A_COLS, 0, A_COLS, 2048, A_COLS, 0);
        for (int l = 0; l < 2; ++l) add(I_AWOUT, (size_t)l * 1536 * 2048, -1, 0, WS_WAOUT + l * SZ_WAOUT, 2048, 0, 2048, 1536, 2048, 0);
        for (int lb = 0; lb < 2; ++lb) {
            const size_t src = (size_t)lb * 2048 * B_COLS_SRC, dst = WS_WBIN + lb * SZ_WBIN; const int go = ((2 + lb) * 5 + 0) * 2048;
            add(I_BWIN, src, I_NORMG, go, dst, B_COLS_SRC, 0, 1536, 2048, 1536, 0);
            add(I_BWIN, src, I_NORMG, go, dst + (size_t)1536 * 2048 * 2, B_COLS_SRC, 1572, 512, 2048, 512, 0);
            add(I_BWIN, src, I_NORMG, go, dst + (size_t)2048 * 2048 * 2, B_COLS_SRC, 1536, 36, 2048, 256, 0);
        }
        for (int lb = 0; lb < 2; ++lb) add(I_BWOUT, (size_t)lb * 2048 * 2048, -1, 0, WS_WBOUT + lb * SZ_WBOUT, 2048, 0, 2048, 2048, 2048, 0);
        for (int l = 0; l < 4; ++l) add(I_MEMWKV, (size_t)l * 2048 * 1024, I_NORMG, (l * 5 + 4) * 2048, WS_WMEM + (size_t)l * 1024 * 2048 * 2, 1024, 0, 1024, 2048, 1024, 0);
        add(I_KVW, 0, I_KVNG, 0, WS_WKV, 3072, 0, 3072, 2048, 3072, 0);
        add(I_WK1, 0, -1, 0, WS_WC1, 512, 0, 512, 4096, 512, 0);
        add(I_WV1, 0, -1, 0, WS_WC1 + SZ_WC1, 512, 0, 512, 4096, 512, 0);
        add(I_WK2, 0, -1, 0, WS_WC2, 128, 0, 128, 512, 256, 0);
        add(I_WV2, 0, -1, 0, WS_WC2 + SZ_WC2, 128, 0, 128, 512, 256, 0);
        p.njobs = n;
    }
    (void)hipMemsetAsync((char*)d_ws + WS_BAR, 0, WS_BAR_BYTES, stream);
    void* args[] = {&p};
    hipError_t e = hipLaunchCooperativeKernel((const void*)mega_fwd, dim3(grid_blocks), dim3(NTHREADS), args, LDS_BYTES, stream);
    if (e != hipSuccess) fprintf(stderr, "cooperative launch failed: %s (grid %d)\n", hipGetErrorString(e), grid_blocks);
}
```

Before: 4.534 ms.

## Restructure mega-kernel: dynamic attention queues, bf16 residual stream, overlapped weight conversion

Several changes land together. Attention work for both mixer types now comes from an atomic-counter dynamic queue instead of a static strided split, and each attention work-group handles 32 query rows per wave with two row blocks that share K/V tile loads. The residual stream is now stored as normalized bf16 plus a per-row scale rather than fp32, which cuts row-op memory traffic at some precision risk. Weight conversion for later layers' down-projections is overlapped into idle blocks during the SwiGLU GEMM, and weight loads use nontemporal reads. The workspace is re-laid out so the KV projection weights sit next to the B input weights and can be fused into one GEMM.

```diff
diff --git a/kernel.hip b/kernel.hip
--- a/kernel.hip
+++ b/kernel.hip
@@ -3,13 +3,6 @@
 #include <cstdio>
 #include <cstring>
 namespace cg = cooperative_groups;
-#define REP_P0 1
-#define REP_GEMM 1
-#define REP_ATT 1
-#define REP_ATTA 1
-#define REP_B1 1
-#define REP_B2 1
-#define REP_SYNC 1
 
 #define LAS __attribute__((address_space(3)))
 typedef unsigned short bf16_t;
@@ -30,12 +23,14 @@
 constexpr size_t WS_WAIN = 0;
 constexpr size_t WS_WAOUT = WS_WAIN + 2 * SZ_WAIN;
 constexpr size_t WS_WBIN = WS_WAOUT + 2 * SZ_WAOUT;
-constexpr size_t WS_WBOUT = WS_WBIN + 2 * SZ_WBIN;
+constexpr size_t SZ_WKV = (size_t)3072 * 2048 * 2;
+constexpr size_t WS_WKV = WS_WBIN + SZ_WBIN;
+constexpr size_t WS_WBIN1 = WS_WKV + SZ_WKV;
+constexpr size_t WS_WBOUT = WS_WBIN1 + SZ_WBIN;
 constexpr size_t WS_WMEM = WS_WBOUT + 2 * SZ_WBOUT;
 constexpr size_t WS_WGU = WS_WMEM + (size_t)4096 * 2048 * 2;
 constexpr size_t WS_WDOWN = WS_WGU + 4 * SZ_WGU;
-constexpr size_t WS_WKV = WS_WDOWN + 4 * SZ_WDOWN;
-constexpr size_t WS_WC1 = WS_WKV + (size_t)3072 * 2048 * 2;
+constexpr size_t WS_WC1 = WS_WDOWN + 4 * SZ_WDOWN;
 constexpr size_t WS_WC2 = WS_WC1 + 2 * SZ_WC1;
 constexpr size_t WS_PROJ = WS_WC2 + 2 * SZ_WC2;
 constexpr size_t WS_OBUF = WS_PROJ + (size_t)NTOK * A_COLS * 2;
@@ -47,7 +42,9 @@
 constexpr size_t WS_HID = WS_MEMHAT + (size_t)1024 * 2048 * 2;
 constexpr size_t WS_KCV = WS_HID + (size_t)2 * 2048 * 512 * 2;
 constexpr size_t WS_SEL = WS_KCV + (size_t)2 * 2048 * 256 * 2;
-constexpr size_t WS_BAR = WS_SEL + (size_t)NTOK * 4 * 4;
+constexpr size_t WS_XS = WS_SEL + (size_t)NTOK * 4 * 4;
+constexpr size_t WS_UM = WS_XS + (size_t)NTOK * 4;
+constexpr size_t WS_BAR = WS_UM + 4096;
 constexpr size_t WS_BAR_BYTES = 16384;
 constexpr size_t WS_END = WS_BAR + WS_BAR_BYTES;
 
@@ -169,7 +166,7 @@
 template <int ACT  > struct EpiBf16 {
     static constexpr bool PERM = true;
     bf16_t* O; int ldc;
-    int hm_heads, seq_shift;
+    int hm_heads, seq_shift; int split_pn; bf16_t* O2; int hm2;
     __device__ __forceinline__ void operator()(const f32x4 (&acc)[2][2][4][2], const Unit& u, int wr, int wc, int fr, int fq) const {
         const int row0 = u.pm * BM + wr * 64 + fr, col0 = u.pn * BM + wc * 32 + 8 * fq;
 #pragma unroll
@@ -183,8 +180,9 @@
                         for (int j = 0; j < 4; ++j) { v0[j] = gelu_tanh(v0[j]); v1[j] = gelu_tanh(v1[j]); } }
                     u32x4 w; w.x = cvt_pk_bf16(v0[0], v0[1]); w.y = cvt_pk_bf16(v0[2], v0[3]); w.z = cvt_pk_bf16(v1[0], v1[1]); w.w = cvt_pk_bf16(v1[2], v1[3]);
                     bf16_t* dst;
-                    if (hm_heads > 0) { const int col = col0 + bj * HALF, b = row >> seq_shift, sq = row & ((1 << seq_shift) - 1);
-                        dst = O + ((((size_t)(b * hm_heads + (col >> 7))) << seq_shift) + sq) * 128 + (col & 127); }
+                    if (hm_heads > 0) { const bool second = u.pn >= split_pn; bf16_t* base = second ? O2 : O; const int nh = second ? hm2 : hm_heads;
+                        const int col = col0 + bj * HALF - (second ? split_pn * BM : 0), b = row >> seq_shift, sq = row & ((1 << seq_shift) - 1);
+                        dst = base + ((((size_t)(b * nh + (col >> 7))) << seq_shift) + sq) * 128 + (col & 127); }
                     else dst = O + (size_t)row * ldc + col0 + bj * HALF;
                     *(u32x4*)dst = w; } }
     }
@@ -311,12 +309,12 @@
 struct Params { const float* in[17]; float* out; unsigned char* ws; JobDesc jobs[MAXJOBS]; int njobs, pad; };
 enum { I_X = 0, I_MEM, I_NORMG, I_AWIN, I_AWOUT, I_BWIN, I_BWOUT, I_MEMWKV, I_WGU, I_WDOWN, I_KVNG, I_KVW, I_PE, I_WK1, I_WK2, I_WV1, I_WV2 };
 
-struct ConvJob { const float* W; const float* gain; bf16_t* dst; int ldw, col0, ncols, K, nrows, mode; };
+struct ConvJob { const float* W; const float* gain; bf16_t* dst; int ldw, col0, ncols, K, nrows, mode, tag; };
 __device__ __forceinline__ bool conv_get(const Params& p, int j, ConvJob& J) {
     if (j >= p.njobs) return false;
     const JobDesc& d = p.jobs[j];
     J.W = p.in[d.in_idx] + d.in_off; J.gain = d.gain_idx >= 0 ? p.in[d.gain_idx] + d.gain_off : nullptr; J.dst = (bf16_t*)(p.ws + d.dst_off);
-    J.ldw = d.ldw; J.col0 = d.col0; J.ncols = d.ncols; J.K = d.K; J.nrows = d.nrows; J.mode = d.mode;
+    J.ldw = d.ldw; J.col0 = d.col0; J.ncols = d.ncols; J.K = d.K; J.nrows = d.nrows; J.mode = d.mode; J.tag = d.pad;
     return true;
 }
 __device__ __forceinline__ void conv_load(const ConvJob& J, int it, int nblk, int lane, f32x4 (&v)[16]) {
@@ -325,7 +323,7 @@
     const int sc = J.mode == 1 ? (((n >> 7) & 1) * 5632 + (n >> 8) * 128 + (n & 127)) : (J.col0 + n);
     const float* src = J.W + (size_t)(k0 + kr) * J.ldw + sc;
 #pragma unroll
-    for (int i = 0; i < 16; ++i) v[i] = ok ? *(const f32x4*)(src + (size_t)(4 * i) * J.ldw) : (f32x4){0.f, 0.f, 0.f, 0.f};
+    for (int i = 0; i < 16; ++i) v[i] = ok ? __builtin_nontemporal_load((const f32x4*)(src + (size_t)(4 * i) * J.ldw)) : (f32x4){0.f, 0.f, 0.f, 0.f};
 }
 __device__ __forceinline__ void conv_emit(const ConvJob& J, LAS float* scr, int it, int nblk, int lane, const f32x4 (&cur)[16]) {
     const int c4 = lane & 15, kr = lane >> 4, nb8 = lane >> 3, c = lane & 7;
@@ -356,32 +354,35 @@
     }
 }
 
-__device__ __forceinline__ void rms_row(const float* xrow, bf16_t* orow, float* copy, int lane) {
+__device__ __forceinline__ void rms_row(const float* xrow, bf16_t* orow, float* scale_out, int lane) {
     const f32x4* xr = (const f32x4*)xrow + lane;
     f32x4 v[8]; float s = 0.f;
 #pragma unroll
     for (int j = 0; j < 8; ++j) { v[j] = xr[64 * j]; s += (v[j].x * v[j].x + v[j].y * v[j].y) + (v[j].z * v[j].z + v[j].w * v[j].w); }
-    const float rs = rsqrtf(wave_sum(s) * (1.f / 2048.f) + 1e-6f);
+    const float ms = wave_sum(s) * (1.f / 2048.f) + 1e-6f, rs = rsqrtf(ms);
     u32x2* o8 = (u32x2*)orow + lane;
 #pragma unroll
     for (int j = 0; j < 8; ++j) { u32x2 w; w.x = pk2(v[j].x * rs, v[j].y * rs); w.y = pk2(v[j].z * rs, v[j].w * rs); o8[64 * j] = w; }
-    if (copy) { f32x4* c4 = (f32x4*)copy + lane;
-#pragma unroll
-        for (int j = 0; j < 8; ++j) c4[64 * j] = v[j]; }
-}
-__device__ __forceinline__ void rowop_row(float* xrow, const bf16_t* orow, const float* gain, bf16_t* hrow, int lane) {
-    const u32x2* o2 = (const u32x2*)orow + lane; f32x4* x4 = (f32x4*)xrow + lane; const f32x4* g4 = (const f32x4*)gain + lane;
+    if (scale_out && lane == 0) *scale_out = sqrtf(ms);
+}
+__device__ __forceinline__ void rowop_row(bf16_t* hrow, float* scale, const bf16_t* orow, const float* gain, float* outrow, int lane) {
+    const u32x2* o2 = (const u32x2*)orow + lane; u32x2* h2 = (u32x2*)hrow + lane; const f32x4* g4 = (const f32x4*)gain + lane;
+    const float sc = *scale;
     f32x4 o[8]; float s = 0.f;
 #pragma unroll
     for (int j = 0; j < 8; ++j) { const u32x2 w = o2[64 * j]; o[j] = (f32x4){bflo(w.x), bfhi(w.x), bflo(w.y), bfhi(w.y)}; s += (o[j].x * o[j].x + o[j].y * o[j].y) + (o[j].z * o[j].z + o[j].w * o[j].w); }
     const float rs = rsqrtf(wave_sum(s) * (1.f / 2048.f) + 1e-6f);
     float s2 = 0.f;
 #pragma unroll
-    for (int j = 0; j < 8; ++j) { const f32x4 g = g4[64 * j]; f32x4 x = x4[64 * j]; x = x + o[j] * rs * g; x4[64 * j] = x; o[j] = x; s2 += (x.x * x.x + x.y * x.y) + (x.z * x.z + x.w * x.w); }
-    const float rs2 = rsqrtf(wave_sum(s2) * (1.f / 2048.f) + 1e-6f);
-    u32x2* o8 = (u32x2*)hrow + lane;
-#pragma unroll
-    for (int j = 0; j < 8; ++j) { u32x2 w; w.x = pk2(o[j].x * rs2, o[j].y * rs2); w.y = pk2(o[j].z * rs2, o[j].w * rs2); o8[64 * j] = w; }
+    for (int j = 0; j < 8; ++j) { const f32x4 g = g4[64 * j]; const u32x2 w = h2[64 * j]; f32x4 x = (f32x4){bflo(w.x), bfhi(w.x), bflo(w.y), bfhi(w.y)} * sc; x = x + o[j] * rs * g; o[j] = x; s2 += (x.x * x.x + x.y * x.y) + (x.z * x.z + x.w * x.w); }
+    if (outrow) { f32x4* x4 = (f32x4*)outrow + lane;
+#pragma unroll
+        for (int j = 0; j < 8; ++j) x4[64 * j] = o[j];
+        return; }
+    const float ms2 = wave_sum(s2) * (1.f / 2048.f) + 1e-6f, rs2 = rsqrtf(ms2);
+#pragma unroll
+    for (int j = 0; j < 8; ++j) { u32x2 w; w.x = pk2(o[j].x * rs2, o[j].y * rs2); w.y = pk2(o[j].z * rs2, o[j].w * rs2); h2[64 * j] = w; }
+    if (lane == 0) *scale = sqrtf(ms2);
 }
 
 typedef short s16x4 __attribute__((ext_vector_type(4)));
@@ -395,6 +396,7 @@
     unsigned tilemask;
     int nkeys, qpos0, kmul, maxdist;
     float slope2;
+    int nrows;
 };
 __device__ __forceinline__ void at_gload(const AttnArgs& A, int kt, int tid, u32x4 (&kr)[2], u32x4 (&vr)[2]) {
 #pragma unroll
@@ -416,77 +418,93 @@
     const s16x4 lo = __builtin_amdgcn_ds_read_tr16_b64_v4i16((LAS s16x4*)p0), hi = __builtin_amdgcn_ds_read_tr16_b64_v4i16((LAS s16x4*)p1);
     return __builtin_shufflevector(lo, hi, 0, 1, 2, 3, 4, 5, 6, 7);
 }
-template <bool USE_SEL>
-__device__ __forceinline__ void attn_core(LAS unsigned char* lds, const AttnArgs& A, unsigned selmask, int tid, f32x4 (&o)[8], float& m, float& l) {
-    const int lane = tid & 63, wave = __builtin_amdgcn_readfirstlane(tid >> 6), fr = lane & 15, fq = lane >> 4, row = wave * 16 + fr, qpos = A.qpos0 + row;
-    bf16x8 qf[4];
-    { const bf16_t* qp = A.q + (size_t)row * A.qstride + 8 * fq;
-#pragma unroll
-      for (int dc = 0; dc < 4; ++dc) qf[dc] = *(const bf16x8*)(qp + 32 * dc); }
-    m = -INFINITY; l = 0.f;
-#pragma unroll
-    for (int db = 0; db < 8; ++db) o[db] = (f32x4){0.f, 0.f, 0.f, 0.f};
+struct AttnPre { bf16x8 qf[2][4]; u32x4 kA[2], vA[2], kB[2], vB[2]; };
+__device__ __forceinline__ void attn_issue_q(const AttnArgs& A, int tid, AttnPre& P) {
+    const int lane = tid & 63, wave = tid >> 6, fr = lane & 15, fq = lane >> 4;
+#pragma unroll
+    for (int rb = 0; rb < 2; ++rb) { const bf16_t* qp = A.q + (size_t)(wave * 32 + rb * 16 + fr) * A.qstride + 8 * fq;
+#pragma unroll
+        for (int dc = 0; dc < 4; ++dc) P.qf[rb][dc] = *(const bf16x8*)(qp + 32 * dc); }
+}
+__device__ __forceinline__ void attn_issue_kv(const AttnArgs& A, int tid, AttnPre& P) {
     unsigned tm = A.tilemask;
     if (tm == 0u) return;
-    const int wq0 = A.qpos0 + 16 * wave;
+    const int k0 = 31 - __builtin_clz(tm); tm &= ~(1u << k0);
+    at_gload(A, k0, tid, P.kA, P.vA);
+    if (tm) { const int k1 = 31 - __builtin_clz(tm); at_gload(A, k1, tid, P.kB, P.vB); }
+}
+template <bool USE_SEL>
+__device__ __forceinline__ void attn_run(LAS unsigned char* lds, const AttnArgs& A, const unsigned (&selmask)[2], int tid, AttnPre& P, f32x4 (&o)[2][8], float (&m)[2], float (&l)[2]) {
+    const int lane = tid & 63, wave = __builtin_amdgcn_readfirstlane(tid >> 6), fr = lane & 15, fq = lane >> 4;
+    bf16x8 (&qf)[2][4] = P.qf;
+#pragma unroll
+    for (int rb = 0; rb < 2; ++rb) { m[rb] = -INFINITY; l[rb] = 0.f;
+#pragma unroll
+        for (int db = 0; db < 8; ++db) o[rb][db] = (f32x4){0.f, 0.f, 0.f, 0.f}; }
+    unsigned tm = A.tilemask;
+    if (tm == 0u) return;
+    const int wr0 = 32 * wave, wq0 = A.qpos0 + wr0;
+    const int qp0 = A.qpos0 + wr0 + fr;
     const bool nomask = A.kmul == 0;
     auto tile = [&](const int kt, const LAS unsigned char* st) {
-        const int dlo = wq0 - 64 * kt - 63, dhi = wq0 + 15 - 64 * kt;
-        const bool tsel = USE_SEL ? (((selmask >> kt) & 1u) != 0u) : true;
-        if (!nomask && (dhi < 0 || dlo > A.maxdist || (USE_SEL && !__any(tsel)))) return;
-        const bool interior = nomask || (dlo >= 0 && dhi <= A.maxdist && (!USE_SEL || __all(tsel)));
-        f32x4 s[4];
+        if (wr0 >= A.nrows) return;
+        const int dlo = wq0 - 64 * kt - 63, dhi = wq0 + 31 - 64 * kt;
+        bool tsel[2]; tsel[0] = USE_SEL ? (((selmask[0] >> kt) & 1u) != 0u) : true; tsel[1] = USE_SEL ? (((selmask[1] >> kt) & 1u) != 0u) : true;
+        if (!nomask && (dhi < 0 || dlo > A.maxdist || (USE_SEL && !__any(tsel[0] || tsel[1])))) return;
+        const bool interior = nomask || (dlo >= 0 && dhi <= A.maxdist && (!USE_SEL || __all(tsel[0] && tsel[1])));
+        f32x4 s[2][4];
         { const LAS unsigned char* kbase = st + fr * AT_ROWB + fq * 16;
 #pragma unroll
-          for (int kb = 0; kb < 4; ++kb) { s[kb] = (f32x4){0.f, 0.f, 0.f, 0.f};
-#pragma unroll
-              for (int dc = 0; dc < 4; ++dc) { const bf16x8 kf = *(const LAS bf16x8*)(kbase + kb * 16 * AT_ROWB + dc * 64); s[kb] = __builtin_amdgcn_mfma_f32_16x16x32_bf16(kf, qf[dc], s[kb], 0, 0, 0); } } }
+          for (int kb = 0; kb < 4; ++kb) { s[0][kb] = (f32x4){0.f, 0.f, 0.f, 0.f}; s[1][kb] = (f32x4){0.f, 0.f, 0.f, 0.f};
+#pragma unroll
+              for (int dc = 0; dc < 4; ++dc) { const bf16x8 kf = *(const LAS bf16x8*)(kbase + kb * 16 * AT_ROWB + dc * 64);
+                  s[0][kb] = __builtin_amdgcn_mfma_f32_16x16x32_bf16(kf, qf[0][dc], s[0][kb], 0, 0, 0); s[1][kb] = __builtin_amdgcn_mfma_f32_16x16x32_bf16(kf, qf[1][dc], s[1][kb], 0, 0, 0); } } }
+        float muse[2];
+        bool moved = false;
+#pragma unroll
+        for (int rb = 0; rb < 2; ++rb) {
+            const int D0r = qp0 + 16 * rb - 64 * kt - 4 * fq, D0 = (USE_SEL && !tsel[rb]) ? -(1 << 30) : D0r;
+            const float B0 = nomask ? 0.f : -A.slope2 * (float)D0r;
+            float tmax = -INFINITY;
+            if (interior) {
+#pragma unroll
+                for (int kb = 0; kb < 4; ++kb)
+#pragma unroll
+                    for (int e = 0; e < 4; ++e) { const float x = fmaf(s[rb][kb][e], SCALE2, fmaf(A.slope2, (float)(16 * kb + e), B0)); s[rb][kb][e] = x; tmax = fmaxf(tmax, x); }
+            } else {
+#pragma unroll
+                for (int kb = 0; kb < 4; ++kb)
+#pragma unroll
+                    for (int e = 0; e < 4; ++e) { const bool valid = (unsigned)(D0 - (16 * kb + e)) <= (unsigned)A.maxdist;
+                        const float x = valid ? fmaf(s[rb][kb][e], SCALE2, fmaf(A.slope2, (float)(16 * kb + e), B0)) : -INFINITY; s[rb][kb][e] = x; tmax = fmaxf(tmax, x); }
+            }
+            tmax = fmaxf(tmax, __shfl_xor(tmax, 16)); tmax = fmaxf(tmax, __shfl_xor(tmax, 32));
+            const float mnew = fmaxf(m[rb], tmax); muse[rb] = (mnew == -INFINITY) ? 0.f : mnew;
+            moved = moved || (mnew != m[rb]);
+            if (!__all(mnew == m[rb])) {
+                const float alpha = __builtin_amdgcn_exp2f(m[rb] - muse[rb]);
+                l[rb] *= alpha;
+#pragma unroll
+                for (int db = 0; db < 8; ++db) o[rb][db] *= alpha;
+            }
+            m[rb] = mnew;
+#pragma unroll
+            for (int kb = 0; kb < 4; ++kb)
+#pragma unroll
+                for (int e = 0; e < 4; ++e) { const float pv = __builtin_amdgcn_exp2f(s[rb][kb][e] - muse[rb]); s[rb][kb][e] = pv; l[rb] += pv; }
+        }
+        (void)moved;
         const int vq = fr >> 2, vp = fr & 3, vS = (vq << 2) | (2 * (fq & 1) + (fq >> 1)), vx0 = ((vp >> 1) ^ vS) & 1, vS14 = vS & 14;
         const LAS unsigned char* vbase = st + AT_TILEB + 256 * (8 * (fq & 1) + 4 * (fq >> 1) + vq) + 8 * (vp & 1);
-        bf16x8 vf0[8];
-#pragma unroll
-        for (int db = 0; db < 8; ++db) { const int co = (((2 * db) ^ vS14) | vx0) << 4; vf0[db] = tr_pair(vbase + co, vbase + 16 * 256 + co); }
-        const int D0 = (USE_SEL && !tsel) ? -(1 << 30) : (qpos - 64 * kt - 4 * fq);
-        const float B0 = nomask ? 0.f : -A.slope2 * (float)(qpos - 64 * kt - 4 * fq);
-        float tmax = -INFINITY;
-        if (interior) {
-#pragma unroll
-            for (int kb = 0; kb < 4; ++kb)
-#pragma unroll
-                for (int e = 0; e < 4; ++e) { const float x = fmaf(s[kb][e], SCALE2, fmaf(A.slope2, (float)(16 * kb + e), B0)); s[kb][e] = x; tmax = fmaxf(tmax, x); }
-        } else {
-#pragma unroll
-            for (int kb = 0; kb < 4; ++kb)
-#pragma unroll
-                for (int e = 0; e < 4; ++e) { const bool valid = (unsigned)(D0 - (16 * kb + e)) <= (unsigned)A.maxdist;
-                    const float x = valid ? fmaf(s[kb][e], SCALE2, fmaf(A.slope2, (float)(16 * kb + e), B0)) : -INFINITY; s[kb][e] = x; tmax = fmaxf(tmax, x); }
-        }
-        tmax = fmaxf(tmax, __shfl_xor(tmax, 16)); tmax = fmaxf(tmax, __shfl_xor(tmax, 32));
-        const float mnew = fmaxf(m, tmax), muse = (mnew == -INFINITY) ? 0.f : mnew;
-        if (!__all(mnew == m)) {
-            const float alpha = __builtin_amdgcn_exp2f(m - muse);
-            l *= alpha;
-#pragma unroll
-            for (int db = 0; db < 8; ++db) o[db] *= alpha;
-        }
-        m = mnew;
-#pragma unroll
-        for (int kb = 0; kb < 4; ++kb)
-#pragma unroll
-            for (int e = 0; e < 4; ++e) { const float pv = __builtin_amdgcn_exp2f(s[kb][e] - muse); s[kb][e] = pv; l += pv; }
-        bf16x8 vf1[8];
-#pragma unroll
-        for (int db = 0; db < 8; ++db) { const int co = (((2 * db) ^ vS14) | vx0) << 4; vf1[db] = tr_pair(vbase + 32 * 256 + co, vbase + 48 * 256 + co); }
-        const bf16x8 pf0 = pack8(s[0], s[1]), pf1 = pack8(s[2], s[3]);
-#pragma unroll
-        for (int db = 0; db < 8; ++db) o[db] = __builtin_amdgcn_mfma_f32_16x16x32_bf16(vf0[db], pf0, o[db], 0, 0, 0);
-#pragma unroll
-        for (int db = 0; db < 8; ++db) o[db] = __builtin_amdgcn_mfma_f32_16x16x32_bf16(vf1[db], pf1, o[db], 0, 0, 0);
+#pragma unroll
+        for (int c = 0; c < 2; ++c) { const bf16x8 pf0 = pack8(s[0][2 * c], s[0][2 * c + 1]), pf1 = pack8(s[1][2 * c], s[1][2 * c + 1]);
+#pragma unroll
+            for (int db = 0; db < 8; ++db) { const int co = (((2 * db) ^ vS14) | vx0) << 4; const bf16x8 vf = tr_pair(vbase + c * 32 * 256 + co, vbase + (c * 32 + 16) * 256 + co);
+                o[0][db] = __builtin_amdgcn_mfma_f32_16x16x32_bf16(vf, pf0, o[0][db], 0, 0, 0); o[1][db] = __builtin_amdgcn_mfma_f32_16x16x32_bf16(vf, pf1, o[1][db], 0, 0, 0); } }
     };
-    u32x4 krA[2], vrA[2], krB[2], vrB[2];
+    u32x4 (&krA)[2] = P.kA; u32x4 (&vrA)[2] = P.vA; u32x4 (&krB)[2] = P.kB; u32x4 (&vrB)[2] = P.vB;
     int k0 = 31 - __builtin_clz(tm); tm &= ~(1u << k0);
     int k1 = -1; if (tm) { k1 = 31 - __builtin_clz(tm); tm &= ~(1u << k1); }
-    at_gload(A, k0, tid, krA, vrA); if (k1 >= 0) at_gload(A, k1, tid, krB, vrB);
     at_lstore(lds, tid, krA, vrA); __syncthreads();
     for (;;) {
         int k2 = -1; if (tm) { k2 = 31 - __builtin_clz(tm); tm &= ~(1u << k2); }
@@ -503,37 +521,56 @@
         if (k2 < 0) break;
         k0 = k2; k1 = k3;
     }
-    l += __shfl_xor(l, 16); l += __shfl_xor(l, 32);
+#pragma unroll
+    for (int rb = 0; rb < 2; ++rb) { l[rb] += __shfl_xor(l[rb], 16); l[rb] += __shfl_xor(l[rb], 32); }
+}
+template <bool USE_SEL>
+__device__ __forceinline__ void attn_core(LAS unsigned char* lds, const AttnArgs& A, const unsigned (&selmask)[2], int tid, f32x4 (&o)[2][8], float (&m)[2], float (&l)[2]) {
+    AttnPre P; attn_issue_q(A, tid, P); attn_issue_kv(A, tid, P); attn_run<USE_SEL>(lds, A, selmask, tid, P, o, m, l);
 }
 __device__ __forceinline__ void at_store_o(bf16_t* orow, const f32x4 (&o)[8], float inv, int fq) {
 #pragma unroll
     for (int db = 0; db < 8; ++db) { u32x2 w; w.x = pg8::cvt_pk_bf16(o[db][0] * inv, o[db][1] * inv); w.y = pg8::cvt_pk_bf16(o[db][2] * inv, o[db][3] * inv); *(u32x2*)(orow + 16 * db + 4 * fq) = w; }
+}
+__device__ __forceinline__ void mem_args(AttnArgs& A, const bf16_t* proj, int nh, int mq0, const bf16_t* memkv, int l, int b, int h, int qb) {
+    A.q = proj + ((size_t)(b * nh + mq0 + h) * SEQ + qb * 256) * HD; A.qstride = HD; A.k = memkv + (size_t)(b * 32 + l * 8 + h) * 256 * HD; A.v = A.k + (size_t)4 * 256 * HD; A.kvstride = HD;
+    A.tilemask = 0xFu; A.nkeys = 256; A.qpos0 = 1 << 20; A.kmul = 0; A.maxdist = 0x7fffffff; A.slope2 = 0.f; A.nrows = 256;
 }
 __device__ __forceinline__ void mem_attn_wg(LAS unsigned char* lds, const bf16_t* proj, int nh, int mq0, const bf16_t* memkv, int l, bf16_t* cat, int ldc, int memoff, int b, int h, int qb, int tid_) {
     int tid = tid_; asm volatile("" : "+v"(tid));
-    const int t0 = b * SEQ + qb * 128;
-    AttnArgs A; A.q = proj + ((size_t)(b * nh + mq0 + h) * SEQ + qb * 128) * HD; A.qstride = HD; A.k = memkv + (size_t)(b * 32 + l * 8 + h) * 256 * HD; A.v = A.k + (size_t)4 * 256 * HD; A.kvstride = HD;
-    A.tilemask = 0xFu; A.nkeys = 256; A.qpos0 = 1 << 20; A.kmul = 0; A.maxdist = 0x7fffffff; A.slope2 = 0.f;
-    f32x4 o[8]; float m, lsum; attn_core<false>(lds, A, 0u, tid, o, m, lsum);
-    const int lane = tid & 63, row = (tid >> 6) * 16 + (lane & 15);
-    at_store_o(cat + (size_t)(t0 + row) * ldc + memoff + h * HD, o, 1.0f / fmaxf(lsum, 1e-30f), lane >> 4);
+    AttnArgs A; mem_args(A, proj, nh, mq0, memkv, l, b, h, qb);
+    const unsigned nosel[2] = {0u, 0u};
+    f32x4 o[2][8]; float m[2], lsum[2]; attn_core<false>(lds, A, nosel, tid, o, m, lsum);
+    const int lane = tid & 63, t0 = b * SEQ + qb * 256;
+#pragma unroll
+    for (int rb = 0; rb < 2; ++rb) { const int row = (tid >> 6) * 32 + rb * 16 + (lane & 15);
+        at_store_o(cat + (size_t)(t0 + row) * ldc + memoff + h * HD, o[rb], 1.0f / fmaxf(lsum[rb], 1e-30f), lane >> 4); }
 }
 __device__ __forceinline__ void dil_attn_wg(LAS unsigned char* lds, const bf16_t* proj, bf16_t* og, float* lse, int b, int hh, int x, int tid_) {
     int tid = tid_; asm volatile("" : "+v"(tid));
-    const int gi = hh >> 3, j = hh & 7, d = gi == 0 ? 1 : (gi == 1 ? 4 : 16), nqb = 16 / d, r = x / nqb, qb = x % nqb, c0 = qb * 128, L = SEQ / d;
+    const int gi = hh >> 3, j = hh & 7, d = gi == 0 ? 1 : (gi == 1 ? 4 : 16), L = SEQ / d, nqb = gi == 0 ? 8 : (gi == 1 ? 2 : 1), r = x / nqb, qb = x % nqb, c0 = qb * 256;
     const float slope = exp2f(-8.0f * (float)(hh + 1) / 24.0f);
     AttnArgs A; A.q = proj + ((size_t)(b * 76 + hh) * SEQ + c0 * d + r) * HD; A.qstride = (size_t)d * HD;
     A.k = proj + ((size_t)(b * 76 + 24 + hh) * SEQ + r) * HD; A.v = A.k + (size_t)24 * SEQ * HD; A.kvstride = (size_t)d * HD;
-    const int ktc = c0 >> 6; A.tilemask = (ktc >= 2 ? (0xFu << (ktc - 2)) : 0x3u); A.nkeys = L; A.qpos0 = c0; A.kmul = 1; A.maxdist = 128; A.slope2 = slope * (float)d * LOG2E;
-    f32x4 o[8]; float m, lsum; attn_core<false>(lds, A, 0u, tid, o, m, lsum);
-    const int lane = tid & 63, fr = lane & 15, fq = lane >> 4, row = (tid >> 6) * 16 + fr;
-    const size_t t = (size_t)b * SEQ + (size_t)(c0 + row) * d + r;
-    at_store_o(og + ((size_t)gi * NTOK + t) * 1024 + j * HD, o, 1.0f / fmaxf(lsum, 1e-30f), fq);
-    if (fq == 0) lse[((size_t)gi * NTOK + t) * 8 + j] = m * LN2 + __logf(fmaxf(lsum, 1e-30f));
-}
-__device__ __forceinline__ void cmp_sel_wg(LAS unsigned char* lds, const bf16_t* proj, const bf16_t* kc, const bf16_t* vc, bf16_t* ocmp, unsigned* sel, int b, int g, int qb, int tid_) {
+    { const int ktc = c0 >> 6, k0 = ktc - 2 < 0 ? 0 : ktc - 2, kend = (ktc + 4 < L / 64 ? ktc + 4 : L / 64) - 1; A.tilemask = (0xffffffffu >> (31 - kend)) & (0xffffffffu << k0); }
+    A.nkeys = L; A.qpos0 = c0; A.kmul = 1; A.maxdist = 128; A.slope2 = slope * (float)d * LOG2E; A.nrows = L - c0 < 256 ? L - c0 : 256;
+    const unsigned nosel[2] = {0u, 0u};
+    f32x4 o[2][8]; float m[2], lsum[2]; attn_core<false>(lds, A, nosel, tid, o, m, lsum);
+    const int lane = tid & 63, fr = lane & 15, fq = lane >> 4;
+#pragma unroll
+    for (int rb = 0; rb < 2; ++rb) { const int row = (tid >> 6) * 32 + rb * 16 + fr;
+        if (row < A.nrows) { const size_t t = (size_t)b * SEQ + (size_t)(c0 + row) * d + r;
+            at_store_o(og + ((size_t)gi * NTOK + t) * 1024 + j * HD, o[rb], 1.0f / fmaxf(lsum[rb], 1e-30f), fq);
+            if (fq == 0) lse[((size_t)gi * NTOK + t) * 8 + j] = m[rb] * LN2 + __logf(fmaxf(lsum[rb], 1e-30f)); } }
+}
+__device__ __forceinline__ void cmp_sel_wg(LAS unsigned char* lds, const bf16_t* proj, const bf16_t* kc, const bf16_t* vc, bf16_t* ocmp, unsigned* sel, unsigned* umw, int b, int g, int qb, int tid_) {
     int tid = tid_; asm volatile("" : "+v"(tid));
     const int lane = tid & 63, wave = tid >> 6, fr = lane & 15, fq = lane >> 4, row = wave * 16 + fr, t0 = b * SEQ + qb * 128, spos_ = qb * 128 + row, cur = spos_ >> 6;
+    bf16x8 qf3[3][4];
+#pragma unroll
+    for (int r = 0; r < 3; ++r) { const bf16_t* qp = proj + ((size_t)(b * 18 + 3 * g + r) * SEQ + qb * 128 + row) * HD + 8 * fq;
+#pragma unroll
+        for (int dc = 0; dc < 4; ++dc) qf3[r][dc] = *(const bf16x8*)(qp + 32 * dc); }
 #pragma unroll
     for (int i = 0; i < 4; ++i) { const int id = tid + 512 * i, n = id >> 4, c16 = id & 15; const size_t off = ((size_t)(b * NCMP + n) * 4 + g) * 256 + 8 * c16;
         *(LAS u32x4*)(lds + n * AT_ROWB + c16 * 16) = *(const u32x4*)(kc + off); *(LAS u32x4*)(lds + 2 * AT_TILEB + n * AT_ROWB + c16 * 16) = *(const u32x4*)(vc + off); }
@@ -541,14 +578,12 @@
     float imp[8];
 #pragma unroll
     for (int kb = 0; kb < 8; ++kb) imp[kb] = 0.f;
+#pragma unroll
     for (int r = 0; r < 3; ++r) {
         const int h = 3 * g + r; const float slope2 = exp2f(-8.0f * (float)(h + 1) / 12.0f) * LOG2E;
         int z = 0; asm volatile("" : "+v"(z));
         const int spos = spos_ + z;
-        bf16x8 qf[4];
-        { const bf16_t* qp = proj + ((size_t)(b * 18 + h) * SEQ + qb * 128 + row) * HD + 8 * fq;
-#pragma unroll
-          for (int dc = 0; dc < 4; ++dc) qf[dc] = *(const bf16x8*)(qp + 32 * dc); }
+        const bf16x8 (&qf)[4] = qf3[r];
         f32x4 s[8];
         { const LAS unsigned char* kbase = lds + fr * AT_ROWB + fq * 16 + z;
 #pragma unroll
@@ -606,43 +641,55 @@
     for (int kb = 0; kb < 8; ++kb) { const int j = 4 * kb + fq; if (rank[kb] < 16 && j <= cur) bits |= 1u << j; }
     bits |= __shfl_xor(bits, 16); bits |= __shfl_xor(bits, 32);
     if (fq == 0) sel[(size_t)(t0 + row) * 4 + g] = bits;
-    __syncthreads();
-}
-__device__ __forceinline__ void nsa_attn_wg(LAS unsigned char* lds, const bf16_t* proj, const bf16_t* kvs, const unsigned* sel, const bf16_t* ocmp, bf16_t* cat, int b, int h, int qb, int tid_) {
+    { unsigned wb = bits;
+#pragma unroll
+      for (int o_ = 1; o_ < 16; o_ <<= 1) wb |= __shfl_xor(wb, o_);
+      LAS unsigned* wgw = (LAS unsigned*)(lds + AT_AUX + 8 * 2048);
+      if (lane == 0) wgw[wave] = wb;
+      __syncthreads();
+      if (tid == 0) umw[(b * 4 + g) * 16 + qb] = wgw[0] | wgw[1] | wgw[2] | wgw[3] | wgw[4] | wgw[5] | wgw[6] | wgw[7]; }
+}
+__device__ __forceinline__ void nsa_window_wg(LAS unsigned char* lds, const bf16_t* proj, const bf16_t* kvs, bf16_t* cat, int b, int h, int qb, int tid_) {
     int tid = tid_; asm volatile("" : "+v"(tid));
-    const int lane = tid & 63, wave = tid >> 6, fr = lane & 15, fq = lane >> 4, row = wave * 16 + fr, g = h / 3, t0 = b * SEQ + qb * 128;
-    const float slope2 = exp2f(-8.0f * (float)(h + 1) / 12.0f) * LOG2E;
-    const unsigned selmask = sel[(size_t)(t0 + row) * 4 + g];
-    unsigned um = selmask;
-#pragma unroll
-    for (int o_ = 1; o_ < 64; o_ <<= 1) um |= __shfl_xor(um, o_);
-    LAS unsigned* wgw = (LAS unsigned*)(lds + AT_AUX + 8 * 2048);
-    if (lane == 0) wgw[wave] = um;
-    __syncthreads();
-    um = wgw[0] | wgw[1] | wgw[2] | wgw[3] | wgw[4] | wgw[5] | wgw[6] | wgw[7];
-    um = __builtin_amdgcn_readfirstlane(um);
-    AttnArgs A; A.q = proj + ((size_t)(b * 18 + h) * SEQ + qb * 128) * HD; A.qstride = HD; A.kvstride = HD; A.nkeys = SEQ; A.qpos0 = qb * 128; A.kmul = 1; A.slope2 = slope2;
+    const int lane = tid & 63, wave = tid >> 6, fr = lane & 15, fq = lane >> 4, g = h / 3, t0 = b * SEQ + qb * 256;
     const bf16_t* kvb = kvs + (size_t)(b * 24 + g) * SEQ * HD;
     constexpr size_t KIND = (size_t)4 * SEQ * HD;
-    A.k = kvb + 2 * KIND; A.v = kvb + 3 * KIND; A.maxdist = 0x7fffffff; A.tilemask = um & (0xffffffffu >> (31 - (2 * qb + 1)));
-    f32x4 os[8]; float m, lsum; attn_core<true>(lds, A, selmask, tid, os, m, lsum);
-    { const float inv = 1.0f / fmaxf(lsum, 1e-30f);
-#pragma unroll
-      for (int db = 0; db < 8; ++db) os[db] *= inv; }
-    A.k = kvb + 4 * KIND; A.v = kvb + 5 * KIND; A.maxdist = 511;
-    { const int k0 = 2 * qb - 8 < 0 ? 0 : 2 * qb - 8, k1 = 2 * qb + 1; A.tilemask = (0xffffffffu >> (31 - k1)) & (0xffffffffu << k0); }
-    f32x4 ow[8]; attn_core<false>(lds, A, 0u, tid, ow, m, lsum);
-    const float invw = 1.0f / fmaxf(lsum, 1e-30f);
-    const bf16_t* gp = proj + ((size_t)(b * 18 + 16) * SEQ + qb * 128 + row) * HD + h * 3;
-    const float g0 = 1.0f / (1.0f + __expf(-bflo((unsigned)gp[0]))), g1 = 1.0f / (1.0f + __expf(-bflo((unsigned)gp[1]))), g2 = invw / (1.0f + __expf(-bflo((unsigned)gp[2])));
-    bf16_t* orow = cat + (size_t)(t0 + row) * 2048 + h * HD + 4 * fq; const bf16_t* crow = ocmp + (size_t)(t0 + row) * 1536 + h * HD + 4 * fq;
-#pragma unroll
-    for (int db = 0; db < 8; ++db) { const u32x2 c = *(const u32x2*)(crow + 16 * db);
-        const float r0 = g0 * bflo(c.x) + g1 * os[db][0] + g2 * ow[db][0], r1 = g0 * bfhi(c.x) + g1 * os[db][1] + g2 * ow[db][1];
-        const float r2 = g0 * bflo(c.y) + g1 * os[db][2] + g2 * ow[db][2], r3 = g0 * bfhi(c.y) + g1 * os[db][3] + g2 * ow[db][3];
-        u32x2 w; w.x = pg8::cvt_pk_bf16(r0, r1); w.y = pg8::cvt_pk_bf16(r2, r3); *(u32x2*)(orow + 16 * db) = w; }
-}
-
+    AttnArgs Aw; Aw.q = proj + ((size_t)(b * 18 + h) * SEQ + qb * 256) * HD; Aw.qstride = HD; Aw.kvstride = HD; Aw.nkeys = SEQ; Aw.qpos0 = qb * 256; Aw.kmul = 1; Aw.nrows = 256;
+    Aw.slope2 = exp2f(-8.0f * (float)(h + 1) / 12.0f) * LOG2E; Aw.k = kvb + 4 * KIND; Aw.v = kvb + 5 * KIND; Aw.maxdist = 511;
+    { const int k0 = 4 * qb - 8 < 0 ? 0 : 4 * qb - 8, k1 = 4 * qb + 3; Aw.tilemask = (0xffffffffu >> (31 - k1)) & (0xffffffffu << k0); }
+    const unsigned nosel[2] = {0u, 0u};
+    f32x4 o[2][8]; float m[2], lsum[2]; attn_core<false>(lds, Aw, nosel, tid, o, m, lsum);
+#pragma unroll
+    for (int rb = 0; rb < 2; ++rb) at_store_o(cat + (size_t)(t0 + wave * 32 + rb * 16 + fr) * 2048 + h * HD, o[rb], 1.0f / fmaxf(lsum[rb], 1e-30f), fq);
+}
+__device__ __forceinline__ void nsa_select_wg(LAS unsigned char* lds, const bf16_t* proj, const bf16_t* kvs, const unsigned* sel, const unsigned* umw, const bf16_t* ocmp, bf16_t* cat, int b, int h, int qb, int tid_) {
+    int tid = tid_; asm volatile("" : "+v"(tid));
+    const int lane = tid & 63, wave = tid >> 6, fr = lane & 15, fq = lane >> 4, g = h / 3, t0 = b * SEQ + qb * 256;
+    const unsigned umv = __hip_atomic_load(umw + (b * 4 + g) * 16 + 2 * qb, __ATOMIC_RELAXED, __HIP_MEMORY_SCOPE_AGENT) | __hip_atomic_load(umw + (b * 4 + g) * 16 + 2 * qb + 1, __ATOMIC_RELAXED, __HIP_MEMORY_SCOPE_AGENT);
+    unsigned selmask[2];
+#pragma unroll
+    for (int rb = 0; rb < 2; ++rb) selmask[rb] = sel[(size_t)(t0 + wave * 32 + rb * 16 + fr) * 4 + g];
+    const bf16_t* kvb = kvs + (size_t)(b * 24 + g) * SEQ * HD;
+    constexpr size_t KIND = (size_t)4 * SEQ * HD;
+    AttnArgs As; As.q = proj + ((size_t)(b * 18 + h) * SEQ + qb * 256) * HD; As.qstride = HD; As.kvstride = HD; As.nkeys = SEQ; As.qpos0 = qb * 256; As.kmul = 1; As.nrows = 256;
+    As.slope2 = exp2f(-8.0f * (float)(h + 1) / 12.0f) * LOG2E; As.k = kvb + 2 * KIND; As.v = kvb + 3 * KIND; As.maxdist = 0x7fffffff;
+    AttnPre Ps; attn_issue_q(As, tid, Ps);
+    const unsigned um = (unsigned)__builtin_amdgcn_readfirstlane((int)umv);
+    As.tilemask = um & (0xffffffffu >> (31 - (4 * qb + 3)));
+    attn_issue_kv(As, tid, Ps);
+    f32x4 o[2][8]; float m[2], lsum[2];
+    attn_run<true>(lds, As, selmask, tid, Ps, o, m, lsum);
+#pragma unroll
+    for (int rb = 0; rb < 2; ++rb) { const int row = wave * 32 + rb * 16 + fr;
+        const bf16_t* gp = proj + ((size_t)(b * 18 + 16) * SEQ + qb * 256 + row) * HD + h * 3;
+        const float g0 = 1.0f / (1.0f + __expf(-bflo((unsigned)gp[0]))), g1 = 1.0f / (fmaxf(lsum[rb], 1e-30f) * (1.0f + __expf(-bflo((unsigned)gp[1])))), g2 = 1.0f / (1.0f + __expf(-bflo((unsigned)gp[2])));
+        bf16_t* orow = cat + (size_t)(t0 + row) * 2048 + h * HD + 4 * fq; const bf16_t* crow = ocmp + (size_t)(t0 + row) * 1536 + h * HD + 4 * fq;
+#pragma unroll
+        for (int db = 0; db < 8; ++db) { const u32x2 c = *(const u32x2*)(crow + 16 * db), wv = *(const u32x2*)(orow + 16 * db);
+            const float r0 = g0 * bflo(c.x) + g1 * o[rb][db][0] + g2 * bflo(wv.x), r1 = g0 * bfhi(c.x) + g1 * o[rb][db][1] + g2 * bfhi(wv.x);
+            const float r2 = g0 * bflo(c.y) + g1 * o[rb][db][2] + g2 * bflo(wv.y), r3 = g0 * bfhi(c.y) + g1 * o[rb][db][3] + g2 * bfhi(wv.y);
+            u32x2 w; w.x = pg8::cvt_pk_bf16(r0, r1); w.y = pg8::cvt_pk_bf16(r2, r3); *(u32x2*)(orow + 16 * db) = w; } }
+}
 __device__ __forceinline__ int opq_tid() { int t = threadIdx.x; asm volatile("" : "+v"(t)); return t; }
 __global__ void __launch_bounds__(NTHREADS, 2) mega_fwd(Params p) {
     extern __shared__ __attribute__((aligned(16))) unsigned char lds_raw[];
@@ -660,34 +707,48 @@
     float* X = p.out;
     bf16_t* XH = (bf16_t*)(ws + WS_XH); bf16_t* PROJ = (bf16_t*)(ws + WS_PROJ); float* OBUF = (float*)(ws + WS_OBUF);
     bf16_t* CAT = (bf16_t*)(ws + WS_CAT); bf16_t* KVS = (bf16_t*)(ws + WS_KVS); bf16_t* MEMKV = (bf16_t*)(ws + WS_MEMKV); bf16_t* MEMHAT = (bf16_t*)(ws + WS_MEMHAT);
-    bf16_t* OG = (bf16_t*)(ws + WS_KVS); float* LSE = (float*)(ws + WS_HID); unsigned* SEL = (unsigned*)(ws + WS_SEL);
+    bf16_t* OG = (bf16_t*)(ws + WS_KVS); float* LSE = (float*)(ws + WS_HID); unsigned* SEL = (unsigned*)(ws + WS_SEL); unsigned* UMW = (unsigned*)(ws + WS_UM); float* XS = (float*)(ws + WS_XS);
     bf16_t* OCMP = (bf16_t*)(ws + WS_OBUF);
     bf16_t* OBF = (bf16_t*)(ws + WS_OBUF + (size_t)NTOK * 2048 * 2);
     bf16_t* HID = (bf16_t*)(ws + WS_HID); bf16_t* KCV = (bf16_t*)(ws + WS_KCV); bf16_t* BLK = (bf16_t*)(ws + WS_OBUF);
     LAS float* wscr = (LAS float*)(lds + wave * 16384);
 
-    for (int rep_ = 0; rep_ < REP_P0; ++rep_) {
+    {
         ConvJob J;
-        for (int j = 0; conv_get(p, j, J); ++j) conv_run(J, wscr, gw, ngw, lane);
+        for (int j = 0; conv_get(p, j, J); ++j) if (J.tag == 0 || G != 256) conv_run(J, wscr, gw, ngw, lane);
         for (int m = gw; m < 1024; m += ngw) rms_row(p.in[I_MEM] + (size_t)m * 2048, MEMHAT + (size_t)m * 2048, nullptr, lane);
-        for (int m = gw; m < NTOK; m += ngw) rms_row(p.in[I_X] + (size_t)m * 2048, XH + (size_t)m * 2048, X + (size_t)m * 2048, lane);
-    }
-    for (int rs_ = 0; rs_ < REP_SYNC; ++rs_) xcd_barrier(gbar);
+        for (int m = gw; m < NTOK; m += ngw) rms_row(p.in[I_X] + (size_t)m * 2048, XH + (size_t)m * 2048, XS + m, lane);
+    }
+    xcd_barrier(gbar);
 
     for (int l = 0; l < 4; ++l) {
         const bool isA = l < 2;
         for (int jb = 0; jb < 3; ++jb) {
-            pg8::Gemm g; bf16_t* O; int ldc; int c = bid; int hm = 0, ssh = 11;
+            pg8::Gemm g; bf16_t* O; int ldc; int c = bid; int hm = 0, ssh = 11, spn = 1 << 20, hm2 = 0; bf16_t* O2 = nullptr;
             if (jb == 0) { g.A = XH; g.M = NTOK; g.K = 2048;
                 if (isA) { g.Bt = (const bf16_t*)(ws + WS_WAIN + l * SZ_WAIN); g.N = A_COLS; O = PROJ; ldc = A_COLS; hm = 76; }
-                else { g.Bt = (const bf16_t*)(ws + WS_WBIN + (l - 2) * SZ_WBIN); g.N = B_COLS; O = PROJ; ldc = B_COLS; hm = 18; } }
+                else { g.Bt = (const bf16_t*)(ws + (l == 2 ? WS_WBIN : WS_WBIN1)); g.N = l == 2 ? B_COLS + 3072 : 2048; O = PROJ; ldc = B_COLS; hm = 18; if (l == 2) { spn = 9; O2 = KVS; hm2 = 24; } } }
             else if (jb == 1) { if (l != 0) continue; g.A = MEMHAT; g.Bt = (const bf16_t*)(ws + WS_WMEM); g.M = 1024; g.N = 4096; g.K = 2048; O = MEMKV; ldc = 4096; c = (bid + 64) % G; hm = 32; ssh = 8; }
-            else { if (l != 2) continue; g.A = XH; g.Bt = (const bf16_t*)(ws + WS_WKV); g.M = NTOK; g.N = 3072; g.K = 2048; O = KVS; ldc = 3072; hm = 24; }
+            else continue;
             pg8::StaticOrder S; S.init(g.M, g.N, G, c);
-            pg8::EpiBf16<0> E{O, ldc, hm, ssh};
-            for (int rep_ = 0; rep_ < REP_GEMM; ++rep_) pg8::gemm_phase(lds, g, S, E);
+            pg8::EpiBf16<0> E{O, ldc, hm, ssh, spn, O2, hm2}; pg8::gemm_phase(lds, g, S, E);
         }
-        for (int rs_ = 0; rs_ < REP_SYNC; ++rs_) xcd_barrier(gbar);
+        xcd_barrier(gbar);
+        auto b_queue = [&](const int ncs) {
+            unsigned* qctr = (unsigned*)(p.ws + WS_BAR) + 3584 + 64 * l;
+            LAS unsigned* qslot = (LAS unsigned*)(lds + AT_AUX + 8 * 2048 + 64);
+            for (;;) {
+                __syncthreads();
+                if (opq_tid() == 0) qslot[0] = __hip_atomic_fetch_add(qctr, 1u, __ATOMIC_RELAXED, __HIP_MEMORY_SCOPE_AGENT);
+                __syncthreads();
+                int it = (int)qslot[0];
+                if (it >= ncs + 512) break;
+                if (it < ncs) { cmp_sel_wg(lds, PROJ, KCV, KCV + (size_t)2048 * 256, OCMP, SEL, UMW, it >> 6, (it >> 4) & 3, it & 15, opq_tid()); continue; }
+                it -= ncs;
+                if (it < 384) { const int qb = 7 - it / 48, j = it % 48; nsa_window_wg(lds, PROJ, KVS, CAT, j / 12, j % 12, qb, opq_tid()); }
+                else { const int u = it - 384; mem_attn_wg(lds, PROJ, 18, 12, MEMKV, l, CAT, 2048, 1536, u >> 5, (u >> 3) & 3, u & 7, opq_tid()); }
+            }
+        };
         if (l == 2) {
             const int lane = opq_tid() & 63;
             for (int it = gw; it < 2 * 2048; it += ngw) {
@@ -698,22 +759,31 @@
                         *(unsigned*)(dst + ll * HD + 2 * lane) = pk2(bflo(v) + e.x, bfhi(v) + e.y); } }
                 else { for (int ll = 0; ll < 32; ++ll) *(unsigned*)(dst + ll * HD + 2 * lane) = 0u; }
             }
-            for (int rs_ = 0; rs_ < REP_SYNC; ++rs_) xcd_barrier(gbar);
+            xcd_barrier(gbar);
             for (int w = 0; w < 2; ++w) { pg8::Gemm g{BLK + (size_t)w * 2048 * 4096, (const bf16_t*)(ws + WS_WC1 + w * SZ_WC1), 2048, 512, 4096};
-                pg8::StaticOrder S; S.init(2048, 512, G, (bid + 128 * w) % G); pg8::EpiBf16<1> E{HID + (size_t)w * 2048 * 512, 512, 0, 11}; for (int rep_ = 0; rep_ < REP_GEMM; ++rep_) pg8::gemm_phase(lds, g, S, E); }
-            for (int rs_ = 0; rs_ < REP_SYNC; ++rs_) xcd_barrier(gbar);
+                pg8::StaticOrder S; S.init(2048, 512, G, (bid + 128 * w) % G); pg8::EpiBf16<1> E{HID + (size_t)w * 2048 * 512, 512, 0, 11, 1 << 20, nullptr, 0}; pg8::gemm_phase(lds, g, S, E); }
+            b_queue(0);
+            xcd_barrier(gbar);
             for (int w = 0; w < 2; ++w) { pg8::Gemm g{HID + (size_t)w * 2048 * 512, (const bf16_t*)(ws + WS_WC2 + w * SZ_WC2), 2048, 256, 512};
-                pg8::StaticOrder S; S.init(2048, 256, G, (bid + 128 * w) % G); pg8::EpiBf16<0> E{KCV + (size_t)w * 2048 * 256, 256, 0, 11}; for (int rep_ = 0; rep_ < REP_GEMM; ++rep_) pg8::gemm_phase(lds, g, S, E); }
-            for (int rs_ = 0; rs_ < REP_SYNC; ++rs_) xcd_barrier(gbar);
+                pg8::StaticOrder S; S.init(2048, 256, G, (bid + 128 * w) % G); pg8::EpiBf16<0> E{KCV + (size_t)w * 2048 * 256, 256, 0, 11, 1 << 20, nullptr, 0}; pg8::gemm_phase(lds, g, S, E); }
+            xcd_barrier(gbar);
         }
         if (isA) {
-            for (int rep_ = 0; rep_ < REP_ATT * REP_ATTA; ++rep_)
-            for (int it = bid; it < 1792; it += G) {
-                if (it < 1536) { const int x = it & 15, bh = it >> 4; dil_attn_wg(lds, PROJ, OG, LSE, bh / 24, bh % 24, x, opq_tid()); }
-                else { const int u = it - 1536; mem_attn_wg(lds, PROJ, 76, 72, MEMKV, l, CAT, 1536, 1024, u >> 6, (u >> 4) & 3, u & 15, opq_tid()); }
+            {
+                unsigned* qctr = (unsigned*)(p.ws + WS_BAR) + 3584 + 64 * l;
+                LAS unsigned* qslot = (LAS unsigned*)(lds + AT_AUX + 8 * 2048 + 64);
+                for (;;) {
+                    __syncthreads();
+                    if (opq_tid() == 0) qslot[0] = __hip_atomic_fetch_add(qctr, 1u, __ATOMIC_RELAXED, __HIP_MEMORY_SCOPE_AGENT);
+                    __syncthreads();
+                    const int it = (int)qslot[0];
+                    if (it >= 1152) break;
+                    if (it < 512) { const int gi = it >> 8, u = it & 255; dil_attn_wg(lds, PROJ, OG, LSE, u >> 6, gi * 8 + ((u >> 3) & 7), u & 7, opq_tid()); }
+                    else if (it < 640) { const int u = it - 512; mem_attn_wg(lds, PROJ, 76, 72, MEMKV, l, CAT, 1536, 1024, u >> 5, (u >> 3) & 3, u & 7, opq_tid()); }
+                    else { const int u = it - 640; dil_attn_wg(lds, PROJ, OG, LSE, u >> 7, 16 + ((u >> 4) & 7), u & 15, opq_tid()); }
+                }
             }
-            for (int rs_ = 0; rs_ < REP_SYNC; ++rs_) xcd_barrier(gbar);
-            for (int rep_ = 0; rep_ < REP_ATT; ++rep_)
+            xcd_barrier(gbar);
             for (int it = bid * NTHREADS + opq_tid(); it < NTOK * 8 * 16; it += G * NTHREADS) { const int c8 = it & 15, tj = it >> 4;
                 const float l0 = LSE[tj], l1 = LSE[(size_t)NTOK * 8 + tj], l2 = LSE[(size_t)2 * NTOK * 8 + tj], mx = fmaxf(l0, fmaxf(l1, l2));
                 float e0 = __expf(l0 - mx), e1 = __expf(l1 - mx), e2 = __expf(l2 - mx); const float inv = 1.0f / (e0 + e1 + e2); e0 *= inv; e1 *= inv; e2 *= inv;
@@ -726,28 +796,41 @@
                 const int t = tj >> 3, j = tj & 7;
                 *(u32x4*)(CAT + (size_t)t * 1536 + j * HD + 8 * c8) = w; }
         } else {
-            for (int rep_ = 0; rep_ < REP_ATT * REP_B1; ++rep_)
-            for (int it = bid; it < 256; it += G) cmp_sel_wg(lds, PROJ, KCV, KCV + (size_t)2048 * 256, OCMP, SEL, it >> 6, (it >> 4) & 3, it & 15, opq_tid());
-            for (int rs_ = 0; rs_ < REP_SYNC; ++rs_) xcd_barrier(gbar);
-            for (int rep_ = 0; rep_ < REP_ATT * REP_B2; ++rep_)
-            for (int kq = bid; kq < 1024; kq += G) {
-                const int rnd = kq >> 8, pos = kq & 255, it = rnd * 256 + ((rnd & 1) ? (255 - pos) : pos);
-                if (it < 768) { const int qb = 15 - it / 48, bh = it % 48; nsa_attn_wg(lds, PROJ, KVS, SEL, OCMP, CAT, bh / 12, bh % 12, qb, opq_tid()); }
-                else { const int u = it - 768; mem_attn_wg(lds, PROJ, 18, 12, MEMKV, l, CAT, 2048, 1536, u >> 6, (u >> 4) & 3, u & 15, opq_tid()); }
+            if (l == 2) { for (int it = bid; it < 256; it += G) cmp_sel_wg(lds, PROJ, KCV, KCV + (size_t)2048 * 256, OCMP, SEL, UMW, it >> 6, (it >> 4) & 3, it & 15, opq_tid()); }
+            else {
+                { pg8::Gemm g{XH, (const bf16_t*)(ws + WS_WBIN1) + (size_t)2048 * 2048, NTOK, 256, 2048}; pg8::StaticOrder S; S.init(NTOK, 256, G, bid);
+                  pg8::EpiBf16<0> E{PROJ, B_COLS, 18, 11, -8, PROJ, 18}; pg8::gemm_phase(lds, g, S, E); }
+                b_queue(256);
+            }
+            xcd_barrier(gbar);
+            {
+                unsigned* qctr = (unsigned*)(p.ws + WS_BAR) + 3840 + 64 * (l - 2);
+                LAS unsigned* qslot = (LAS unsigned*)(lds + AT_AUX + 8 * 2048 + 64);
+                for (;;) {
+                    __syncthreads();
+                    if (opq_tid() == 0) qslot[0] = __hip_atomic_fetch_add(qctr, 1u, __ATOMIC_RELAXED, __HIP_MEMORY_SCOPE_AGENT);
+                    __syncthreads();
+                    const int it = (int)qslot[0];
+                    if (it >= 384) break;
+                    const int qb = 7 - it / 48, j = it % 48; nsa_select_wg(lds, PROJ, KVS, SEL, UMW, OCMP, CAT, j / 12, j % 12, qb, opq_tid());
+                }
             }
         }
-        for (int rs_ = 0; rs_ < REP_SYNC; ++rs_) xcd_barrier(gbar);
+        xcd_barrier(gbar);
         for (int hf = 0; hf < 2; ++hf) {
             if (hf == 1) { pg8::Gemm g{XH, (const bf16_t*)(ws + WS_WGU + l * SZ_WGU), NTOK, 11264, 2048}; pg8::StaticOrder S; S.init(NTOK, 11264, G, bid);
-                pg8::EpiSwiGLU E{PROJ, DFF}; for (int rep_ = 0; rep_ < REP_GEMM; ++rep_) pg8::gemm_phase(lds, g, S, E); for (int rs_ = 0; rs_ < REP_SYNC; ++rs_) xcd_barrier(gbar); }
+                pg8::EpiSwiGLU E{PROJ, DFF}; pg8::gemm_phase(lds, g, S, E);
+                if (bid >= 128 && G == 256) { ConvJob J; for (int j = 0; conv_get(p, j, J); ++j) if (J.tag == l + 1) conv_run(J, wscr, (bid - 128) * NWAVES + wave, 128 * NWAVES, opq_tid() & 63); }
+                xcd_barrier(gbar); }
             { pg8::Gemm g; g.M = NTOK; g.N = 2048;
               if (hf == 0) { g.A = CAT; g.K = isA ? 1536 : 2048; g.Bt = isA ? (const bf16_t*)(ws + WS_WAOUT + l * SZ_WAOUT) : (const bf16_t*)(ws + WS_WBOUT + (l - 2) * SZ_WBOUT); }
               else { g.A = PROJ; g.K = DFF; g.Bt = (const bf16_t*)(ws + WS_WDOWN + l * SZ_WDOWN); }
-              pg8::StaticOrder S; S.init(NTOK, 2048, G, bid); pg8::EpiBf16<0> E{OBF, 2048, 0, 11}; for (int rep_ = 0; rep_ < REP_GEMM; ++rep_) pg8::gemm_phase(lds, g, S, E); }
-            for (int rs_ = 0; rs_ < REP_SYNC; ++rs_) xcd_barrier(gbar);
+              pg8::StaticOrder S; S.init(NTOK, 2048, G, bid); pg8::EpiBf16<0> E{OBF, 2048, 0, 11, 1 << 20, nullptr, 0}; pg8::gemm_phase(lds, g, S, E); }
+            xcd_barrier(gbar);
             const float* gain = p.in[I_NORMG] + (l * 5 + (hf == 0 ? 1 : 3)) * 2048;
-            for (int m = gw; m < NTOK; m += ngw) rowop_row(X + (size_t)m * 2048, OBF + (size_t)m * 2048, gain, XH + (size_t)m * 2048, opq_tid() & 63);
-            for (int rs_ = 0; rs_ < REP_SYNC; ++rs_) xcd_barrier(gbar);
+            const bool fin = (l == 3 && hf == 1);
+            for (int m = gw; m < NTOK; m += ngw) rowop_row(XH + (size_t)m * 2048, XS + m, OBF + (size_t)m * 2048, gain, fin ? X + (size_t)m * 2048 : nullptr, opq_tid() & 63);
+            xcd_barrier(gbar);
         }
     }
 }
@@ -776,11 +859,11 @@
         auto add = [&](int in_idx, size_t in_off, int gain_idx, int gain_off, size_t dst_off, int ldw, int col0, int ncols, int K, int nrows, int mode) {
             JobDesc& d = p.jobs[n++]; d.in_idx = in_idx; d.in_off = in_off; d.gain_idx = gain_idx; d.gain_off = gain_off; d.dst_off = dst_off; d.ldw = ldw; d.col0 = col0; d.ncols = ncols; d.K = K; d.nrows = nrows; d.mode = mode; d.pad = 0; };
         for (int l = 0; l < 4; ++l) add(I_WGU, (size_t)l * 2048 * 11264, I_NORMG, (l * 5 + 2) * 2048, WS_WGU + l * SZ_WGU, 11264, 0, 11264, 2048, 11264, 1);
-        for (int l = 0; l < 4; ++l) add(I_WDOWN, (size_t)l * 5632 * 2048, -1, 0, WS_WDOWN + l * SZ_WDOWN, 2048, 0, 2048, 5632, 2048, 0);
+        for (int l = 0; l < 4; ++l) { add(I_WDOWN, (size_t)l * 5632 * 2048, -1, 0, WS_WDOWN + l * SZ_WDOWN, 2048, 0, 2048, 5632, 2048, 0); p.jobs[n - 1].pad = l; }
         for (int l = 0; l < 2; ++l) add(I_AWIN, (size_t)l * 2048 * A_COLS, I_NORMG, (l * 5 + 0) * 2048, WS_WAIN + l * SZ_WAIN, A_COLS, 0, A_COLS, 2048, A_COLS, 0);
         for (int l = 0; l < 2; ++l) add(I_AWOUT, (size_t)l * 1536 * 2048, -1, 0, WS_WAOUT + l * SZ_WAOUT, 2048, 0, 2048, 1536, 2048, 0);
         for (int lb = 0; lb < 2; ++lb) {
-            const size_t src = (size_t)lb * 2048 * B_COLS_SRC, dst = WS_WBIN + lb * SZ_WBIN; const int go = ((2 + lb) * 5 + 0) * 2048;
+            const size_t src = (size_t)lb * 2048 * B_COLS_SRC, dst = lb == 0 ? WS_WBIN : WS_WBIN1; const int go = ((2 + lb) * 5 + 0) * 2048;
             add(I_BWIN, src, I_NORMG, go, dst, B_COLS_SRC, 0, 1536, 2048, 1536, 0);
             add(I_BWIN, src, I_NORMG, go, dst + (size_t)1536 * 2048 * 2, B_COLS_SRC, 1572, 512, 2048, 512, 0);
             add(I_BWIN, src, I_NORMG, go, dst + (size_t)2048 * 2048 * 2, B_COLS_SRC, 1536, 36, 2048, 256, 0);
```

Result: faster. 4.270 ms (-5.8%).
